# Optimization experiments

Measured on AMD Instinct MI355X. Metric: run time of the kernel, lower is better.

Reference implementation:

```python
"""One inference step of a 2-layer hybrid streaming encoder trunk (chunk size 64).

Layer 0 (mixer A): gated linear attention (GLA) with a low-rank data-dependent decay and a carried per-head state.
Layer 1 (mixer B): chunk-band softmax attention. Each frame reads its own chunk and the previous 8 chunks, with a learned per-head bias indexed by the clipped relative distance. Its K/V are produced once (YOCO style) from the residual stream after the last A layer and shared by every B layer.
Every layer is a macaron of half-step SwiGLU FFN, token mixer, half-step SwiGLU FFN. Each sub-layer is post-LayerNorm with DeepNorm residual scaling, x <- LN(alpha*x + gate*sublayer(mod(x))), and is modulated by adaLN shift/scale/gate computed from a per-sequence conditioning vector c.

Inputs (N_A = DEPTH//2 GLA layers, N_B = DEPTH - N_A band-attention layers, NB = min(512, PAST_LEN)):
  x_prompt (BATCH, SEQ, D_MODEL), x_sample (DEC_BATCH, DEC_SEQ, D_MODEL)
  state_gla (N_A, DEC_BATCH, 4, 256, 512)      carried GLA matrix state
  cache_band_k, cache_band_v (DEC_BATCH, NB, 16, 128)  newest shared K/V rows (positions PAST_LEN-NB..PAST_LEN-1)
  c_prompt (BATCH, D_MODEL), c_sample (DEC_BATCH, D_MODEL)
  followed by the weights.
Output tuple:
  y_prompt (BATCH, SEQ, D_MODEL)
  y_sample (DEC_BATCH, DEC_SEQ, D_MODEL)
  new_state_gla_prompt (N_A, BATCH, 4, 256, 512)       GLA state after the prompt frames
  new_state_gla_sample (N_A, DEC_BATCH, 4, 256, 512)   GLA state after the new frames
  new_band_k_prompt, new_band_v_prompt (BATCH, min(512, SEQ), 16, 128)  newest shared K/V rows of the prompt
  new_band_k_sample, new_band_v_sample (DEC_BATCH, DEC_SEQ, 16, 128)    shared K/V rows of the new frames
"""
import jax, jax.numpy as jnp
from jax import lax

D_MODEL = 2048
BATCH = 1
SEQ = 16384
DEPTH = 2
DEC_BATCH = 8
DEC_SEQ = 16
PAST_LEN = 2048

CHUNK = 64
N_LAYERS_A = DEPTH // 2
N_LAYERS_B = DEPTH - N_LAYERS_A
GLA_HEADS = 4
GLA_DK = D_MODEL // 2
GLA_DV = D_MODEL
GLA_HK = GLA_DK // GLA_HEADS
GLA_HV = GLA_DV // GLA_HEADS
GLA_GATE_RANK = 16
GLA_GATE_NORMALIZER = 16.0
GLA_BLOCK = CHUNK
ATT_HEADS = 16
ATT_HD = D_MODEL // ATT_HEADS
PAST_CHUNKS = 8
BAND_PAST = PAST_CHUNKS * CHUNK
BAND = BAND_PAST + CHUNK
MAX_REL = 256
N_REL = 2 * MAX_REL + 1
D_FF = 5504
ALPHA = (2 * DEPTH) ** 0.25
BETA = (8 * DEPTH) ** -0.25
ADA_SCALE = 0.5
LN_EPS = 1e-5
RMS_EPS = 1e-6
NEG = -1e30


def layer_norm(x, g, b):
    xf = x.astype(jnp.float32)
    mu = jnp.mean(xf, -1, keepdims=True)
    var = jnp.mean(jnp.square(xf - mu), -1, keepdims=True)
    return ((xf - mu) * lax.rsqrt(var + LN_EPS)).astype(x.dtype) * g + b


def modulate(x, shift, scale):
    return x * (1 + scale[:, None, :]) + shift[:, None, :]


def post_norm(x, y, gate, g, b):
    return layer_norm(ALPHA * x + (1 + gate)[:, None, :] * y, g, b)


def swiglu(h, w_up, w_down):
    a, u = jnp.split(h @ w_up, 2, axis=-1)
    return (jax.nn.silu(a) * u) @ w_down


def gla_chunked(q, k, v, log_a, s0):
    '''Per-token causal GLA recurrence S_t = diag(a_t) S_{t-1} + k_t v_t^T, o_t = q_t S_t,
    evaluated in blocks of GLA_BLOCK frames. q,k,log_a: (B,T,H,K); v: (B,T,H,V); s0: (B,H,K,V).'''
    B, T, H, K = q.shape
    V = v.shape[-1]
    L = GLA_BLOCK
    pad = (-T) % L
    f32 = jnp.float32
    if pad:
        pw = ((0, 0), (0, pad), (0, 0), (0, 0))
        q, k, v, log_a = (jnp.pad(t, pw) for t in (q, k, v, log_a))
    N = (T + pad) // L
    qf = q.astype(f32).reshape(B, N, L, H, K)
    kf = k.astype(f32).reshape(B, N, L, H, K)
    vf = v.astype(f32).reshape(B, N, L, H, V)
    b = jnp.cumsum(log_a.astype(f32).reshape(B, N, L, H, K), axis=2)
    b_last = b[:, :, -1:]
    q_t = qf * jnp.exp(b)
    k_t = kf * jnp.exp(-b)
    k_dec = kf * jnp.exp(b_last - b)
    causal = jnp.tril(jnp.ones((L, L), bool))
    scores = jnp.where(causal, jnp.einsum('bnihk,bnjhk->bnhij', q_t, k_t), 0.0)
    o_intra = jnp.einsum('bnhij,bnjhv->bnihv', scores, vf)
    decay = jnp.exp(b_last[:, :, 0])

    def step(S, xs):
        q_n, kd_n, v_n, dec_n = xs
        o = jnp.einsum('blhk,bhkv->blhv', q_n, S)
        S = dec_n[..., None] * S + jnp.einsum('blhk,blhv->bhkv', kd_n, v_n)
        return S, o

    xs = (jnp.moveaxis(q_t, 1, 0), jnp.moveaxis(k_dec, 1, 0), jnp.moveaxis(vf, 1, 0), jnp.moveaxis(decay, 1, 0))
    S, o_inter = lax.scan(step, s0.astype(f32), xs)
    o = (o_intra + jnp.moveaxis(o_inter, 0, 1)).reshape(B, N * L, H, V)[:, :T]
    return o.astype(v.dtype), S.astype(s0.dtype)


def gla_mixer(h, s0, w_in, w_gk2, b_gk, g_norm, w_out):
    B, T, _ = h.shape
    proj = h @ w_in
    cuts = [GLA_DK, 2 * GLA_DK, 2 * GLA_DK + GLA_DV, 2 * GLA_DK + 2 * GLA_DV]
    q, k, v, g, gk_low = jnp.split(proj, cuts, axis=-1)
    log_a = jax.nn.log_sigmoid((gk_low @ w_gk2 + b_gk).astype(jnp.float32)) / GLA_GATE_NORMALIZER
    q = q.reshape(B, T, GLA_HEADS, GLA_HK) * (GLA_HK ** -0.5)
    k = k.reshape(B, T, GLA_HEADS, GLA_HK)
    v = v.reshape(B, T, GLA_HEADS, GLA_HV)
    log_a = log_a.reshape(B, T, GLA_HEADS, GLA_HK)
    o, s_new = gla_chunked(q, k, v, log_a, s0)
    of = o.astype(jnp.float32)
    on = (of * lax.rsqrt(jnp.mean(jnp.square(of), -1, keepdims=True) + RMS_EPS)).astype(h.dtype) * g_norm
    o = on * jax.nn.silu(g.reshape(B, T, GLA_HEADS, GLA_HV))
    return o.reshape(B, T, GLA_DV) @ w_out, s_new


def rel_bias_matrix(table, n_q, n_k, offset):
    dist = offset + jnp.arange(n_q)[:, None] - jnp.arange(n_k)[None, :]
    idx = jnp.clip(dist, -MAX_REL, MAX_REL) + MAX_REL
    return table[:, idx].astype(jnp.float32)


def attend(q, k, v, bias, valid=None):
    s = jnp.einsum('bihd,bjhd->bhij', q, k).astype(jnp.float32) * (ATT_HD ** -0.5) + bias
    if valid is not None:
        s = jnp.where(valid, s, NEG)
    p = jax.nn.softmax(s, axis=-1).astype(v.dtype)
    return jnp.einsum('bhij,bjhd->bihd', p, v)


def band_attention_prompt(q, k, v, table):
    B, T, H, Dh = q.shape
    n_chunks = T // CHUNK
    pw = ((0, 0), (BAND_PAST, 0), (0, 0), (0, 0))
    kp, vp = jnp.pad(k, pw), jnp.pad(v, pw)
    bias = rel_bias_matrix(table, CHUNK, BAND, BAND_PAST)
    key_local = jnp.arange(BAND)

    def one_chunk(n):
        start = n * CHUNK
        qc = lax.dynamic_slice_in_dim(q, start, CHUNK, axis=1)
        kc = lax.dynamic_slice_in_dim(kp, start, BAND, axis=1)
        vc = lax.dynamic_slice_in_dim(vp, start, BAND, axis=1)
        valid = (start - BAND_PAST + key_local) >= 0
        return attend(qc, kc, vc, bias, valid)

    o = lax.map(one_chunk, jnp.arange(n_chunks))
    return jnp.moveaxis(o, 0, 1).reshape(B, T, H, Dh)


def band_attention_sample(q, k_new, v_new, past_k, past_v, table):
    n_past = past_k.shape[1]
    S = q.shape[1]
    k = jnp.concatenate([past_k, k_new], axis=1)
    v = jnp.concatenate([past_v, v_new], axis=1)
    bias = rel_bias_matrix(table, S, n_past + S, n_past)
    return attend(q, k, v, bias)


def shared_kv(x, cs, w_ada_kv, b_ada_kv, w_kv):
    B, T, _ = x.shape
    shift, scale = jnp.split(cs @ w_ada_kv + b_ada_kv, 2, axis=-1)
    k, v = jnp.split(modulate(x, shift, scale) @ w_kv, 2, axis=-1)
    return k.reshape(B, T, ATT_HEADS, ATT_HD), v.reshape(B, T, ATT_HEADS, ATT_HD)


def trunk(x, c, gla_s0, past_k, past_v, w_ada, b_ada, ln_g, ln_b, w_ffn_up, w_ffn_down,
          w_a_in, w_a_gk2, b_a_gk, g_a_norm, w_a_out, w_ada_kv, b_ada_kv, w_kv,
          w_b_q, rel_bias, w_b_out):
    B, T, D = x.shape
    cs = jax.nn.silu(c)
    gla_states = []
    k_sh = v_sh = None
    for l in range(DEPTH):
        if l == N_LAYERS_A:
            k_sh, v_sh = shared_kv(x, cs, w_ada_kv, b_ada_kv, w_kv)
        ada = (cs @ w_ada[l] + b_ada[l]).reshape(B, 3, 3, D)
        y = 0.5 * swiglu(modulate(x, ada[:, 0, 0], ada[:, 0, 1]), w_ffn_up[l, 0], w_ffn_down[l, 0])
        x = post_norm(x, y, ada[:, 0, 2], ln_g[l, 0], ln_b[l, 0])
        h = modulate(x, ada[:, 1, 0], ada[:, 1, 1])
        if l < N_LAYERS_A:
            y, s_new = gla_mixer(h, gla_s0[l], w_a_in[l], w_a_gk2[l], b_a_gk[l], g_a_norm[l], w_a_out[l])
            gla_states.append(s_new)
        else:
            j = l - N_LAYERS_A
            q = (h @ w_b_q[j]).reshape(B, T, ATT_HEADS, ATT_HD)
            if past_k is None:
                o = band_attention_prompt(q, k_sh, v_sh, rel_bias[j])
            else:
                o = band_attention_sample(q, k_sh, v_sh, past_k, past_v, rel_bias[j])
            y = o.reshape(B, T, D) @ w_b_out[j]
        x = post_norm(x, y, ada[:, 1, 2], ln_g[l, 1], ln_b[l, 1])
        y = 0.5 * swiglu(modulate(x, ada[:, 2, 0], ada[:, 2, 1]), w_ffn_up[l, 1], w_ffn_down[l, 1])
        x = post_norm(x, y, ada[:, 2, 2], ln_g[l, 2], ln_b[l, 2])
    return x, jnp.stack(gla_states), k_sh, v_sh


def setup_inputs(seed: int = 0) -> dict:
    key = jax.random.key(seed)
    ks = iter(jax.random.split(key, 40))

    def nrm(shape, s=1.0):
        return jax.random.normal(next(ks), shape, jnp.float32) * s

    D = D_MODEL
    n_band = min(BAND_PAST, PAST_LEN)
    inv_d = D ** -0.5
    w_a_in = jnp.concatenate([
        nrm((N_LAYERS_A, D, 2 * GLA_DK), inv_d),
        nrm((N_LAYERS_A, D, GLA_DV), inv_d * BETA),
        nrm((N_LAYERS_A, D, GLA_DV + GLA_GATE_RANK), inv_d)], axis=-1)
    w_kv = jnp.concatenate([nrm((D, D), inv_d), nrm((D, D), inv_d * BETA)], axis=-1)
    return {
        'x_prompt': nrm((BATCH, SEQ, D)),
        'x_sample': nrm((DEC_BATCH, DEC_SEQ, D)),
        'state_gla': nrm((N_LAYERS_A, DEC_BATCH, GLA_HEADS, GLA_HK, GLA_HV)),
        'cache_band_k': nrm((DEC_BATCH, n_band, ATT_HEADS, ATT_HD)),
        'cache_band_v': nrm((DEC_BATCH, n_band, ATT_HEADS, ATT_HD)),
        'c_prompt': nrm((BATCH, D)),
        'c_sample': nrm((DEC_BATCH, D)),
        'w_ada': nrm((DEPTH, D, 9 * D), ADA_SCALE * inv_d),
        'b_ada': nrm((DEPTH, 9 * D), 0.02),
        'ln_g': 1.0 + nrm((DEPTH, 3, D), 0.02),
        'ln_b': nrm((DEPTH, 3, D), 0.02),
        'w_ffn_up': nrm((DEPTH, 2, D, 2 * D_FF), inv_d),
        'w_ffn_down': nrm((DEPTH, 2, D_FF, D), D_FF ** -0.5 * BETA),
        'w_a_in': w_a_in,
        'w_a_gk2': nrm((N_LAYERS_A, GLA_GATE_RANK, GLA_DK), GLA_GATE_RANK ** -0.5),
        'b_a_gk': nrm((N_LAYERS_A, GLA_DK), 0.1),
        'g_a_norm': 1.0 + nrm((N_LAYERS_A, GLA_HV), 0.02),
        'w_a_out': nrm((N_LAYERS_A, GLA_DV, D), GLA_DV ** -0.5 * BETA),
        'w_ada_kv': nrm((D, 2 * D), ADA_SCALE * inv_d),
        'b_ada_kv': nrm((2 * D,), 0.02),
        'w_kv': w_kv,
        'w_b_q': nrm((N_LAYERS_B, D, D), inv_d),
        'rel_bias': nrm((N_LAYERS_B, ATT_HEADS, N_REL), 0.5),
        'w_b_out': nrm((N_LAYERS_B, D, D), inv_d * BETA),
    }


def reference(x_prompt, x_sample, state_gla, cache_band_k, cache_band_v, c_prompt, c_sample,
              w_ada, b_ada, ln_g, ln_b, w_ffn_up, w_ffn_down, w_a_in, w_a_gk2, b_a_gk,
              g_a_norm, w_a_out, w_ada_kv, b_ada_kv, w_kv, w_b_q, rel_bias, w_b_out):
    gla_zero = jnp.zeros((N_LAYERS_A, x_prompt.shape[0], GLA_HEADS, GLA_HK, GLA_HV), state_gla.dtype)
    y_prompt, s_gla_p, k_p, v_p = trunk(
        x_prompt, c_prompt, gla_zero, None, None, w_ada, b_ada, ln_g, ln_b, w_ffn_up, w_ffn_down,
        w_a_in, w_a_gk2, b_a_gk, g_a_norm, w_a_out, w_ada_kv, b_ada_kv, w_kv, w_b_q, rel_bias, w_b_out)
    y_sample, s_gla_s, k_s, v_s = trunk(
        x_sample, c_sample, state_gla, cache_band_k, cache_band_v, w_ada, b_ada, ln_g, ln_b,
        w_ffn_up, w_ffn_down, w_a_in, w_a_gk2, b_a_gk, g_a_norm, w_a_out, w_ada_kv, b_ada_kv,
        w_kv, w_b_q, rel_bias, w_b_out)
    n_keep = min(BAND_PAST, x_prompt.shape[1])
    k_p_new = k_p[:, -n_keep:]
    v_p_new = v_p[:, -n_keep:]
    return (y_prompt, y_sample, s_gla_p, s_gla_s, k_p_new, v_p_new, k_s, v_s)
```

## Files before the change

kernel.hip:

```cpp
#include <hip/hip_runtime.h>
#include <cstdio>
#include <cstdint>
#ifndef PG8_ALIGN_EPI
#define PG8_ALIGN_EPI true
#endif
#ifndef PG8_WGM
#define PG8_WGM 4
#endif
#ifndef PG8_SP2
#define PG8_SP2 true
#endif
constexpr int NWAVES = 8;
constexpr int D = 2048, TP = 16384, NSR = 128, MR = 16512, MP = 16640, FF = 5504, FF2 = 11008;
constexpr int NCH = 264;
constexpr int ADA_LD = 40960;
constexpr float LN_EPS = 1e-5f, RMS_EPS = 1e-6f;
constexpr size_t O_YP = 0, O_YS = 33554432, O_SP = 33816576, O_SS = 34340864, O_KP = 38535168, O_VP = 39583744, O_KS = 40632320, O_VS = 40894464;
constexpr size_t MiB = 1u << 20;
constexpr size_t WS_CTL = 0, CTL_ZERO_BYTES = 1 * MiB;
constexpr size_t WS_ADA = 1 * MiB;
constexpr size_t SZ_WUP = (size_t)FF2 * D * 2, SZ_WDN = (size_t)D * FF * 2, SZ_SQ = (size_t)D * D * 2;
constexpr size_t WS_WUP = 3 * MiB;
constexpr size_t WS_WDN = WS_WUP + 4 * SZ_WUP;
constexpr size_t WS_WAN = WS_WDN + 4 * SZ_WDN;
constexpr size_t WS_WAV = WS_WAN + (size_t)4352 * D * 2;
constexpr size_t WS_WAO = WS_WAV + SZ_SQ;
constexpr size_t WS_WK = WS_WAO + SZ_SQ, WS_WV = WS_WK + SZ_SQ, WS_WQ = WS_WV + SZ_SQ, WS_WBO = WS_WQ + SZ_SQ;
constexpr size_t WS_VTC = WS_WBO + SZ_SQ;
constexpr size_t SZ_F32ACT = (size_t)MP * D * 4, SZ_B16ACT = (size_t)MP * D * 2;
constexpr size_t WS_ZSP = WS_VTC + (size_t)8 * 2048 * 512 * 2;
constexpr size_t WS_XS = WS_ZSP + (size_t)21 * 128 * D * 4;
constexpr size_t WS_STAT = WS_XS + (size_t)128 * D * 4;
constexpr size_t WS_XA = WS_STAT + (size_t)TP * 2 * 4;
constexpr size_t WS_ZB0 = WS_XA, WS_ZB1 = WS_XA + SZ_B16ACT;
constexpr size_t WS_Z = WS_XA + SZ_F32ACT;
constexpr size_t WS_H = WS_Z + SZ_F32ACT;
constexpr size_t WS_H2 = WS_H + SZ_B16ACT;
constexpr size_t WS_R1 = WS_H2 + SZ_B16ACT;
constexpr size_t WS_HID = WS_R1;
constexpr size_t SZ_HID = (size_t)MP * FF * 2;
constexpr size_t WS_QG = WS_R1, WS_KG = WS_QG + (size_t)MP * 1024 * 2, WS_GG = WS_KG + (size_t)MP * 1024 * 2, WS_VTG = WS_GG + SZ_B16ACT;
constexpr size_t WS_GKL = WS_VTG + SZ_B16ACT;
constexpr size_t WS_QT = WS_GKL + (size_t)MP * 16 * 4;
constexpr size_t SZ_QT = (size_t)NCH * 4 * 64 * 256 * 2;
constexpr size_t WS_KDT = WS_QT + SZ_QT;
constexpr size_t WS_P = WS_KDT + SZ_QT;
constexpr size_t WS_DEC = WS_P + (size_t)NCH * 4 * 64 * 64 * 2;
constexpr size_t WS_UT = WS_DEC + (size_t)NCH * 4 * 256 * 4;
constexpr size_t WS_GLA_END = WS_UT + (size_t)NCH * 4 * 512 * 256 * 2;
constexpr size_t WS_KB = WS_R1 + ((SZ_HID + 255) / 256) * 256;
constexpr size_t WS_VTB = WS_KB + SZ_B16ACT;
constexpr size_t WS_ATT_END = WS_VTB + SZ_B16ACT;
constexpr size_t WS_END = WS_GLA_END > WS_ATT_END ? WS_GLA_END : WS_ATT_END;
static_assert(WS_END <= (size_t)1442840576, "d_ws map exceeds the guaranteed workspace (4 x largest input)");
static_assert(WS_WUP % 256 == 0 && WS_WDN % 256 == 0 && WS_XA % 256 == 0 && WS_R1 % 256 == 0 && WS_KB % 256 == 0 && WS_QT % 256 == 0 && WS_UT % 256 == 0 && WS_P % 256 == 0 && WS_DEC % 256 == 0, "alignment");
constexpr int CW_BAR = 4096, CW_WORK = 2048;
constexpr int RING_BYTES = 131072, LDS_BYTES = 147456, LDSCTL_OFF = LDS_BYTES - 512, MISC_OFF = LDSCTL_OFF + 320;

struct Args { const float* in[24]; float* out; unsigned char* ws; };
typedef const __attribute__((address_space(4))) Args* ArgsP;
__device__ __forceinline__ int fresh_tid() { int t; asm volatile("v_mov_b32 %0, %1" : "=v"(t) : "v"(threadIdx.x)); return t; }
#ifndef WT_STORES
#define WT_STORES 0
#endif
template <class V> __device__ __forceinline__ void st16_wt(void* p, const V& v) {
    static_assert(sizeof(V) == 16, "st16_wt stores 16 bytes");
#if WT_STORES
    asm volatile("global_store_dwordx4 %0, %1, off sc1\n\ts_nop 2" :: "v"(p), "v"(v) : "memory");
#else
    *(V*)p = v;
#endif
}
#define GAS __attribute__((address_space(1)))
#define LAS __attribute__((address_space(3)))
typedef unsigned short bf16;
typedef unsigned v4u __attribute__((ext_vector_type(4)));
typedef unsigned v2u __attribute__((ext_vector_type(2)));
typedef float f32x4 __attribute__((ext_vector_type(4)));
typedef float f32x2v __attribute__((ext_vector_type(2)));
typedef short bf16x8 __attribute__((ext_vector_type(8)));
typedef short s16x4 __attribute__((ext_vector_type(4)));
#define LDS_WAIT() asm volatile("s_waitcnt lgkmcnt(0)" ::: "memory")
#define VM_WAIT() asm volatile("s_waitcnt vmcnt(0)" ::: "memory")
__device__ __forceinline__ unsigned f2bf(float f) { unsigned u = __builtin_bit_cast(unsigned, f); return (u + 0x7fffu + ((u >> 16) & 1u)) >> 16; }
typedef __bf16 bf16x2_t __attribute__((ext_vector_type(2)));
__device__ __forceinline__ unsigned pk2(float lo, float hi) { const f32x2v v = {lo, hi}; const bf16x2_t b = __builtin_convertvector(v, bf16x2_t); return __builtin_bit_cast(unsigned, b); }
__device__ __forceinline__ float bf2f(unsigned short b) { return __builtin_bit_cast(float, ((unsigned)b) << 16); }
__device__ __forceinline__ float wave_sum(float v) {
#pragma unroll
    for (int o = 1; o < 64; o <<= 1) v += __shfl_xor(v, o);
    return v;
}
__device__ __forceinline__ void swap16(float& a, float& b) { asm("s_nop 1\n\tv_permlane16_swap_b32 %0, %1" : "+v"(a), "+v"(b)); }
__device__ __forceinline__ void swap32(float& a, float& b) { asm("s_nop 1\n\tv_permlane32_swap_b32 %0, %1" : "+v"(a), "+v"(b)); }
__device__ __forceinline__ float rows_max(float x) { float a = x, b = x; swap16(a, b); float t = fmaxf(a, b); a = t; b = t; swap32(a, b); return fmaxf(a, b); }
__device__ __forceinline__ float rows_sum(float x) { float a = x, b = x; swap16(a, b); float t = a + b; a = t; b = t; swap32(a, b); return a + b; }
__device__ __forceinline__ float silu(float a) { return a / (1.0f + __expf(-a)); }
#define MFMA16(a, b, c) __builtin_amdgcn_mfma_f32_16x16x32_bf16((a), (b), (c), 0, 0, 0)
constexpr int FFc = 5504;
__device__ __forceinline__ int tr_nmap(int kind, int n, int coff) {
    if (kind == 1) {
        const int pn = n >> 8, bj = (n >> 7) & 1, wc = (n >> 5) & 3, fq = (n >> 3) & 3, nn = (n >> 2) & 1, i = n & 3;
        return nn * FFc + 128 * pn + 32 * wc + 16 * bj + 4 * fq + i;
    }
    if (kind == 3) {
        if (n < 2048) return n;
        if (n < 4096) return 4096 + (n - 2048);
        if (n < 4112) return 6144 + (n - 4096);
        return -1;
    }
    return n + coff;
}
__device__ __forceinline__ int tr_kmap(int kind, int k) {
    if (kind == 2) return (k & ~31) | (((k >> 2) & 1) << 4) | (((k >> 3) & 3) << 2) | (k & 3);
    return k;
}
constexpr int I_UP = 256 * 43, I_DN = 688 * 8, I_AN = 256 * 17, I_SQ = 256 * 8, I_CV = 64 * 8;
constexpr int CV_B1 = I_UP;
constexpr int CV_B2 = CV_B1 + I_DN + I_AN + 2 * I_SQ + I_UP + I_DN;
constexpr int CV_B3 = CV_B2 + 2 * I_SQ + I_UP + I_DN + 2 * I_SQ;
constexpr int CV_END = CV_B3 + I_UP + I_DN + 8 * I_CV;
__device__ __forceinline__ void cv_item(ArgsP a, int it, int lane) {
    const float* W; unsigned char* ws = a->ws; bf16* WT; int ldw, ldt, nblk, kind = 0, coff = 0; int r = it;
#define CV_UP(m) { W = a->in[11] + (size_t)(m) * 2048 * 11008; ldw = 11008; ldt = 2048; nblk = 43; kind = 1; WT = (bf16*)(ws + WS_WUP + (size_t)(m) * SZ_WUP); }
#define CV_DN(m) { W = a->in[12] + (size_t)(m) * 5504 * 2048; ldw = 2048; ldt = 5504; nblk = 8; kind = 2; WT = (bf16*)(ws + WS_WDN + (size_t)(m) * SZ_WDN); }
#define CV_SQ(src, ld, co, dst) { W = (src); ldw = (ld); ldt = 2048; nblk = 8; coff = (co); WT = (bf16*)(ws + (dst)); }
    if (r < I_UP) CV_UP(0)
    else if ((r -= I_UP) < I_DN) CV_DN(0)
    else if ((r -= I_DN) < I_AN) { W = a->in[13]; ldw = 6160; ldt = 2048; nblk = 17; kind = 3; WT = (bf16*)(ws + WS_WAN); }
    else if ((r -= I_AN) < I_SQ) CV_SQ(a->in[13], 6160, 2048, WS_WAV)
    else if ((r -= I_SQ) < I_SQ) CV_SQ(a->in[17], 2048, 0, WS_WAO)
    else if ((r -= I_SQ) < I_UP) CV_UP(1)
    else if ((r -= I_UP) < I_DN) CV_DN(1)
    else if ((r -= I_DN) < I_SQ) CV_SQ(a->in[20], 4096, 0, WS_WK)
    else if ((r -= I_SQ) < I_SQ) CV_SQ(a->in[20], 4096, 2048, WS_WV)
    else if ((r -= I_SQ) < I_UP) CV_UP(2)
    else if ((r -= I_UP) < I_DN) CV_DN(2)
    else if ((r -= I_DN) < I_SQ) CV_SQ(a->in[21], 2048, 0, WS_WQ)
    else if ((r -= I_SQ) < I_SQ) CV_SQ(a->in[23], 2048, 0, WS_WBO)
    else if ((r -= I_SQ) < I_UP) CV_UP(3)
    else if ((r -= I_UP) < I_DN) CV_DN(3)
    else { r -= I_DN; const int b = r / I_CV; r -= b * I_CV; W = a->in[4] + (size_t)b * 512 * 2048; ldw = 2048; ldt = 512; nblk = 8; WT = (bf16*)(ws + WS_VTC + (size_t)b * 2048 * 512 * 2); }
#undef CV_UP
#undef CV_DN
#undef CV_SQ
    const int kb = r / nblk, nb = r - kb * nblk, k0 = 8 * kb, nrow = 256 * nb + 4 * lane;
    const int col = tr_nmap(kind, nrow, coff);
    f32x4 v[8];
#pragma unroll
    for (int e = 0; e < 8; ++e) { v[e] = (f32x4){0.f, 0.f, 0.f, 0.f}; if (col >= 0) v[e] = __builtin_nontemporal_load((const f32x4*)(W + (size_t)tr_kmap(kind, k0 + e) * ldw + col)); }
#pragma unroll
    for (int j = 0; j < 4; ++j) {
        const v4u o = {pk2(v[0][j], v[1][j]), pk2(v[2][j], v[3][j]), pk2(v[4][j], v[5][j]), pk2(v[6][j], v[7][j])};
        *(v4u*)(WT + (size_t)(nrow + j) * ldt + k0) = o; }
}
__device__ __forceinline__ void cv_gap(ArgsP a, int lo, int hi, int g, int per, bool flush, int gw, int NGW, int lane) {
    for (int j = 0; flush || j < per; ++j) {
        const int it = lo + (g * per + j) * NGW + gw;
        if (it >= hi) break;
        cv_item(a, it, lane);
    }
}
namespace pg8 {
#define PG8_LAS __attribute__((address_space(3)))
typedef unsigned short bf16_t;
typedef short bf16x8 __attribute__((ext_vector_type(8)));
typedef float f32x4 __attribute__((ext_vector_type(4)));
typedef unsigned u32x4 __attribute__((ext_vector_type(4)));
constexpr int BM = 256, BK = 64, HALF = 128, HTB = HALF * BK * 2  , STAGE_BYTES = 8 * HTB, NXCD = 8, WGM = PG8_WGM;

__host__ __device__ __forceinline__ int lds_byte(int r, int c) { const int st = (r >> 4) * 2 + (c >> 5), rr = r & 15, cc = c & 31, ob = rr * 64 + cc * 2; return st * 1024 + (ob ^ (((ob >> 9) & 1) << 5)); }
__host__ __device__ __forceinline__ void stage_rc(int b, int& R, int& C) { const int st = b / 1024, sb = b % 1024, swz = sb ^ (((sb >> 9) & 1) << 5); R = (st >> 1) * 16 + swz / 64; C = (st & 1) * 32 + (swz % 64) / 2; }
__host__ __device__ __forceinline__ int perm32(int rho) { const int n = rho >> 4, i = rho & 15; return 8 * (i >> 2) + 4 * n + (i & 3); }

struct Unit { int pm, pn; };
struct Gemm { const bf16_t* A; const bf16_t* Bt; int M, N, K; };

struct StaticOrder {
    int nM, nN, nwg, G, c;
    __host__ __device__ void init(int M, int N, int G_, int c_) { nM = M / BM; nN = N / BM; nwg = nM * nN; G = G_; c = c_; }
    __host__ __device__ bool next(int i, Unit& u) const {
        const long L = (long)i * G + c; if (L >= nwg) return false;
        int wgid = (int)L; { const int q = nwg / NXCD, r = nwg % NXCD, xcd = wgid % NXCD, off = wgid / NXCD; wgid = (xcd < r ? xcd * (q + 1) : r * (q + 1) + (xcd - r) * q) + off; }
        const int nig = WGM * nN, gid = wgid / nig, fm = gid * WGM, gsz = (nM - fm) < WGM ? (nM - fm) : WGM;
        u.pm = fm + ((wgid % nig) % gsz); u.pn = (wgid % nig) / gsz; return true;
    }
    __device__ __forceinline__ void a_ready(const Unit&) const {}
    __device__ __forceinline__ void done(const Unit&) const {}
};

__device__ __forceinline__ unsigned cvt_pk_bf16(float lo, float hi) { unsigned r; asm volatile("v_cvt_pk_bf16_f32 %0, %1, %2" : "=v"(r) : "v"(lo), "v"(hi)); return r; }
constexpr int E_D = 2048, E_TP = 16384, E_MR = 16512, E_MP = 16640, E_FF = 5504, E_ADA_LD = 40960;
typedef float f32x2 __attribute__((ext_vector_type(2)));
constexpr float E_ALPHA = 1.41421356237309515f;
__device__ __forceinline__ float silu_f(float a) { return a * __builtin_amdgcn_rcpf(1.0f + __expf(-a)); }
struct UnitX { int g, pm, pn, kt0, nkt; };
template <int NM0, int NN0, int NM1, int NN1, int NM2, int NN2, int NPCS, int PCS_NN, int NKT>
struct SegOrder {
    int G, c;
    static constexpr int C0 = NM0 * NN0, C1 = NM1 * NN1, C2 = NM2 * NN2, CP = NPCS * PCS_NN, TOT = C0 + C1 + C2 + CP;
    __device__ __forceinline__ bool next(int i, UnitX& u) const {
        int L = i * G + c; if (L >= TOT) return false;
        int g = 0, nM = NM0, nN = NN0; bool piece = false;
        if (L >= C0) { L -= C0; g = 1; nM = NM1; nN = NN1;
            if (L >= C1) { L -= C1; g = 2; nM = NM2; nN = NN2;
                if (L >= C2) { L -= C2; g = 3; piece = true; nM = 1; nN = 1; } } }
        constexpr int PNN = PCS_NN > 0 ? PCS_NN : 1;
        const int pc = L / PNN, ppn = L - pc * PNN;
        const int nwg = nM * nN;
        int wgid = piece ? 0 : L; { const int q = nwg / NXCD, r = nwg % NXCD, xcd = wgid % NXCD, off = wgid / NXCD; wgid = (xcd < r ? xcd * (q + 1) : r * (q + 1) + (xcd - r) * q) + off; }
        const int nig = WGM * nN, gid = wgid / nig, fm = gid * WGM, gsz = (nM - fm) < WGM ? (nM - fm) : WGM;
        const int pm_n = fm + ((wgid % nig) % gsz), pn_n = (wgid % nig) / gsz;
        u.g = g; u.pm = piece ? 64 : pm_n; u.pn = piece ? ppn : pn_n; u.kt0 = piece ? 4 * pc : 0; u.nkt = piece ? ((pc == NPCS - 1) ? NKT - 4 * (NPCS - 1) : 4) : NKT;
        return true;
    }
};
__device__ __forceinline__ void epi_up(const f32x4 (&acc)[2][2][4][2], const UnitX& u, int wr, int wc, int fr, int fq, bf16_t* Hd) {
    const int row0 = u.pm * BM + wr * 64 + fr, p0 = u.pn * 128 + wc * 32 + 8 * fq;
#pragma unroll
    for (int ai = 0; ai < 2; ++ai)
#pragma unroll
        for (int m = 0; m < 4; ++m) {
            const int row = row0 + ai * HALF + m * 16;
            const f32x4 a0 = acc[ai][0][m][0], u0 = acc[ai][0][m][1], a1 = acc[ai][1][m][0], u1 = acc[ai][1][m][1];
            u32x4 w;
            w.x = cvt_pk_bf16(silu_f(a0[0]) * u0[0], silu_f(a0[1]) * u0[1]); w.y = cvt_pk_bf16(silu_f(a0[2]) * u0[2], silu_f(a0[3]) * u0[3]);
            w.z = cvt_pk_bf16(silu_f(a1[0]) * u1[0], silu_f(a1[1]) * u1[1]); w.w = cvt_pk_bf16(silu_f(a1[2]) * u1[2], silu_f(a1[3]) * u1[3]);
            st16_wt(Hd + (size_t)row * E_FF + p0, w);
        }
}
template <int XMODE, int OUTF32>
__device__ __forceinline__ void epi_res(const f32x4 (&acc)[2][2][4][2], const UnitX& u, int wr, int wc, int fr, int fq, const void* xsrc, const float* stat, const float* lg, const float* lb, void* zdst, const float* gate, float s) {
    const int row0 = u.pm * BM + wr * 64 + fr, col0 = u.pn * BM + wc * 32 + 8 * fq;
    f32x4 g1[2][2], ag[2][2], ab[2][2];
#pragma unroll
    for (int bj = 0; bj < 2; ++bj)
#pragma unroll
        for (int n = 0; n < 2; ++n) { const int c = col0 + bj * HALF + 4 * n; g1[bj][n] = (*(const f32x4*)(gate + c) + 1.0f) * s;
            if (XMODE) { ag[bj][n] = *(const f32x4*)(lg + c) * E_ALPHA; ab[bj][n] = *(const f32x4*)(lb + c) * E_ALPHA; } }
#pragma unroll
    for (int ai = 0; ai < 2; ++ai)
#pragma unroll
        for (int m = 0; m < 4; ++m) {
            const int row = row0 + ai * HALF + m * 16; const size_t ro = (size_t)row * E_D;
            float mu = 0.f, rs = 1.f; if (XMODE) { const f32x2 st = *(const f32x2*)(stat + 2 * (size_t)row); mu = st.x; rs = st.y; }
#pragma unroll
            for (int bj = 0; bj < 2; ++bj) { const int c = col0 + bj * HALF;
                f32x4 z0, z1;
                if (XMODE) { const u32x4 w = *(const u32x4*)((const bf16_t*)xsrc + ro + c);
                    const f32x4 t0 = {__uint_as_float(w.x << 16), __uint_as_float(w.x & 0xffff0000u), __uint_as_float(w.y << 16), __uint_as_float(w.y & 0xffff0000u)};
                    const f32x4 t1 = {__uint_as_float(w.z << 16), __uint_as_float(w.z & 0xffff0000u), __uint_as_float(w.w << 16), __uint_as_float(w.w & 0xffff0000u)};
                    z0 = (t0 - mu) * rs * ag[bj][0] + ab[bj][0] + g1[bj][0] * acc[ai][bj][m][0];
                    z1 = (t1 - mu) * rs * ag[bj][1] + ab[bj][1] + g1[bj][1] * acc[ai][bj][m][1];
                } else { const f32x4 x0 = *(const f32x4*)((const float*)xsrc + ro + c), x1 = *(const f32x4*)((const float*)xsrc + ro + c + 4);
                    z0 = x0 * E_ALPHA + g1[bj][0] * acc[ai][bj][m][0]; z1 = x1 * E_ALPHA + g1[bj][1] * acc[ai][bj][m][1]; }
                if (OUTF32) { *(f32x4*)((float*)zdst + ro + c) = z0; *(f32x4*)((float*)zdst + ro + c + 4) = z1; }
                else { u32x4 w; w.x = cvt_pk_bf16(z0[0], z0[1]); w.y = cvt_pk_bf16(z0[2], z0[3]); w.z = cvt_pk_bf16(z1[0], z1[1]); w.w = cvt_pk_bf16(z1[2], z1[3]); st16_wt((bf16_t*)zdst + ro + c, w); }
            }
            asm volatile("" ::: "memory");
        }
}
__device__ __forceinline__ void epi_part(const f32x4 (&acc)[2][2][4][2], const UnitX& u, int wr, int wc, int fr, int fq, float* ZSP) {
    const int r0 = wr * 64 + fr, col0 = u.pn * BM + wc * 32 + 8 * fq; float* base = ZSP + (size_t)(u.kt0 >> 2) * 128 * E_D;
#pragma unroll
    for (int m = 0; m < 4; ++m) {
        float* zr = base + (size_t)(r0 + m * 16) * E_D;
#pragma unroll
        for (int bj = 0; bj < 2; ++bj)
#pragma unroll
            for (int n = 0; n < 2; ++n) st16_wt(zr + col0 + bj * HALF + 4 * n, acc[0][bj][m][n]);
    }
}
__device__ __forceinline__ void epi_b16(const f32x4 (&acc)[2][2][4][2], const UnitX& u, int wr, int wc, int fr, int fq, bf16_t* O, int ldc, int colt, float sc) {
    const int row0 = u.pm * BM + wr * 64 + fr, col0 = colt + wc * 32 + 8 * fq;
#pragma unroll
    for (int ai = 0; ai < 2; ++ai)
#pragma unroll
        for (int m = 0; m < 4; ++m) {
            const int row = row0 + ai * HALF + m * 16;
#pragma unroll
            for (int bj = 0; bj < 2; ++bj) {
                const f32x4 v0 = acc[ai][bj][m][0] * sc, v1 = acc[ai][bj][m][1] * sc;
                u32x4 w; w.x = cvt_pk_bf16(v0[0], v0[1]); w.y = cvt_pk_bf16(v0[2], v0[3]); w.z = cvt_pk_bf16(v1[0], v1[1]); w.w = cvt_pk_bf16(v1[2], v1[3]);
                st16_wt(O + (size_t)row * ldc + col0 + bj * HALF, w);
            }
        }
}
__device__ __forceinline__ void epi_kout(const f32x4 (&acc)[2][2][4][2], const UnitX& u, int wr, int wc, int fr, int fq, float* fp, int fdelta) {
    if (u.pm < 62) return;
    const int row0 = u.pm * BM + wr * 64 + fr, col0 = u.pn * BM + wc * 32 + 8 * fq;
#pragma unroll
    for (int ai = 0; ai < 2; ++ai)
#pragma unroll
        for (int m = 0; m < 4; ++m) {
            const int row = row0 + ai * HALF + m * 16;
            if (row < E_MR) {
                float* dst = fp + (row < E_TP ? (size_t)(row - (E_TP - 512)) * E_D : (size_t)fdelta + (size_t)(row - E_TP) * E_D);
#pragma unroll
                for (int bj = 0; bj < 2; ++bj) { *(f32x4*)(dst + col0 + bj * HALF) = acc[ai][bj][m][0]; *(f32x4*)(dst + col0 + bj * HALF + 4) = acc[ai][bj][m][1]; }
            }
        }
}
__device__ __forceinline__ void epi_vout(const f32x4 (&acc)[2][2][4][2], const UnitX& u, int wr, int wc, int fr, int fq, float* fp, int fdelta) {
    if (u.pn < 62) return;
    const int row0 = u.pm * BM + wr * 64 + fr, col0 = u.pn * BM + wc * 32 + 8 * fq;
#pragma unroll
    for (int ai = 0; ai < 2; ++ai)
#pragma unroll
        for (int m = 0; m < 4; ++m) {
            const int row = row0 + ai * HALF + m * 16;
#pragma unroll
            for (int bj = 0; bj < 2; ++bj)
#pragma unroll
                for (int j = 0; j < 8; ++j) { const int t = col0 + bj * HALF + j; const float v = j < 4 ? acc[ai][bj][m][0][j & 3] : acc[ai][bj][m][1][j & 3];
                    if (t < E_MR) fp[(t < E_TP ? (size_t)(t - (E_TP - 512)) * E_D : (size_t)fdelta + (size_t)(t - E_TP) * E_D) + row] = v; }
        }
}
#define OPS_AP ArgsP ap = a; asm volatile("" : "+s"(ap))
template <size_t WOFF, int CVLO, int CVHI, int CVPER> struct OpsUp {
    static constexpr int KROW = E_D; ArgsP a; int G;
    __device__ __forceinline__ void gap(int ui, bool last, int tid) const { if (CVHI > CVLO) { OPS_AP; cv_gap(ap, CVLO, CVHI, ui, CVPER, last, (int)blockIdx.x * 8 + (tid >> 6), G * 8, tid & 63); } }
    __device__ __forceinline__ const char* abase(int) const { return (const char*)(a->ws + WS_H); }
    __device__ __forceinline__ const char* bbase(int) const { return (const char*)(a->ws + WOFF); }
    __device__ __forceinline__ void operator()(const f32x4 (&acc)[2][2][4][2], const UnitX& u, int wr, int wc, int fr, int fq) const { OPS_AP; epi_up(acc, u, wr, wc, fr, fq, (bf16_t*)(ap->ws + WS_HID)); }
};
template <size_t AOFF, size_t WOFF, int KR, int SUB, int GOFF, int SHALF> struct OpsRes {
    static constexpr int KROW = KR; ArgsP a; int G;
    __device__ __forceinline__ void gap(int, bool, int) const {}
    __device__ __forceinline__ const char* abase(int) const { return (const char*)(a->ws + AOFF); }
    __device__ __forceinline__ const char* bbase(int) const { return (const char*)(a->ws + WOFF); }
    __device__ __forceinline__ void operator()(const f32x4 (&acc)[2][2][4][2], const UnitX& u, int wr, int wc, int fr, int fq) const { OPS_AP;
        if (u.g == 0) {
            const void* xsrc = SUB == 0 ? (const void*)ap->in[0] : (const void*)(ap->ws + (((SUB - 1) & 1) ? WS_ZB1 : WS_ZB0));
            void* zdst = (void*)(ap->ws + ((SUB & 1) ? WS_ZB1 : WS_ZB0));
            constexpr int PS = SUB > 0 ? SUB - 1 : 0;
            epi_res<(SUB > 0), 0>(acc, u, wr, wc, fr, fq, xsrc, (const float*)(ap->ws + WS_STAT), ap->in[9] + PS * E_D, ap->in[10] + PS * E_D, zdst, (const float*)(ap->ws + WS_ADA) + GOFF, SHALF ? 0.5f : 1.0f);
        } else epi_part(acc, u, wr, wc, fr, fq, (float*)(ap->ws + WS_ZSP)); }
};
struct OpsAin {
    static constexpr int KROW = E_D; ArgsP a; int G;
    __device__ __forceinline__ void gap(int, bool, int) const {}
    __device__ __forceinline__ const char* abase(int g) const { return (const char*)(a->ws + (g == 0 ? WS_H : WS_WAV)); }
    __device__ __forceinline__ const char* bbase(int g) const { return (const char*)(a->ws + (g == 0 ? WS_WAN : WS_H)); }
    __device__ __forceinline__ void operator()(const f32x4 (&acc)[2][2][4][2], const UnitX& u, int wr, int wc, int fr, int fq) const { OPS_AP;
        if (u.g == 1) { epi_b16(acc, u, wr, wc, fr, fq, (bf16_t*)(ap->ws + WS_VTG), E_MP, u.pn * BM, 1.0f); return; }
        const int pn = u.pn;
        if (pn < 4) epi_b16(acc, u, wr, wc, fr, fq, (bf16_t*)(ap->ws + WS_QG), 1024, pn * BM, 0.0625f);
        else if (pn < 8) epi_b16(acc, u, wr, wc, fr, fq, (bf16_t*)(ap->ws + WS_KG), 1024, (pn - 4) * BM, 1.0f);
        else if (pn < 16) epi_b16(acc, u, wr, wc, fr, fq, (bf16_t*)(ap->ws + WS_GG), 2048, (pn - 8) * BM, 1.0f);
        else if (wc == 0 && fq < 2) { float* GKL = (float*)(ap->ws + WS_GKL); const int row0 = u.pm * BM + wr * 64 + fr;
#pragma unroll
            for (int ai = 0; ai < 2; ++ai)
#pragma unroll
                for (int m = 0; m < 4; ++m) { float* dst = GKL + (size_t)(row0 + ai * HALF + m * 16) * 16 + 8 * fq; *(f32x4*)dst = acc[ai][0][m][0]; *(f32x4*)(dst + 4) = acc[ai][0][m][1]; } }
    }
};
template <size_t WUPOFF, int CVLO, int CVHI, int CVPER> struct OpsKVUp {
    static constexpr int KROW = E_D; ArgsP a; int G;
    __device__ __forceinline__ void gap(int ui, bool last, int tid) const { if (CVHI > CVLO) { OPS_AP; cv_gap(ap, CVLO, CVHI, ui, CVPER, last, (int)blockIdx.x * 8 + (tid >> 6), G * 8, tid & 63); } }
    __device__ __forceinline__ const char* abase(int g) const { return (const char*)(a->ws + (g == 0 ? WS_H2 : (g == 1 ? WS_WV : WS_H))); }
    __device__ __forceinline__ const char* bbase(int g) const { return (const char*)(a->ws + (g == 0 ? WS_WK : (g == 1 ? WS_H2 : WUPOFF))); }
    __device__ __forceinline__ void operator()(const f32x4 (&acc)[2][2][4][2], const UnitX& u, int wr, int wc, int fr, int fq) const { OPS_AP;
        if (u.g == 2) epi_up(acc, u, wr, wc, fr, fq, (bf16_t*)(ap->ws + WS_HID));
        else if (u.g == 0) { epi_b16(acc, u, wr, wc, fr, fq, (bf16_t*)(ap->ws + WS_KB), E_D, u.pn * BM, 1.0f); epi_kout(acc, u, wr, wc, fr, fq, ap->out + O_KP, (int)(O_KS - O_KP)); }
        else { epi_b16(acc, u, wr, wc, fr, fq, (bf16_t*)(ap->ws + WS_VTB), E_MP, u.pn * BM, 1.0f); epi_vout(acc, u, wr, wc, fr, fq, ap->out + O_VP, (int)(O_VS - O_VP)); } }
};
struct OpsQ {
    static constexpr int KROW = E_D; ArgsP a; int G;
    __device__ __forceinline__ void gap(int, bool, int) const {}
    __device__ __forceinline__ const char* abase(int) const { return (const char*)(a->ws + WS_H); }
    __device__ __forceinline__ const char* bbase(int) const { return (const char*)(a->ws + WS_WQ); }
    __device__ __forceinline__ void operator()(const f32x4 (&acc)[2][2][4][2], const UnitX& u, int wr, int wc, int fr, int fq) const { OPS_AP;
        if (u.g == 0) epi_b16(acc, u, wr, wc, fr, fq, (bf16_t*)(ap->ws + WS_H2), E_D, u.pn * BM, 1.0f);
        else epi_part(acc, u, wr, wc, fr, fq, (float*)(ap->ws + WS_ZSP)); }
};
template <class Ops, class Sched>
__device__ __forceinline__ void gemm_phase2(PG8_LAS unsigned char* lds, const Sched& S, const Ops& E, const bool skip_epi = false) {
    constexpr bool ALIGN_EPI = PG8_ALIGN_EPI, SP2 = PG8_SP2;
    const int tid = fresh_tid(), wid = __builtin_amdgcn_readfirstlane(tid >> 6), lane = tid & 63, wr = wid >> 2, wc = wid & 3, fr = lane & 15, fq = lane >> 4;
    constexpr int K = Ops::KROW;
    unsigned voffA[2], voffB[2];
#pragma unroll
    for (int i = 0; i < 2; ++i) { int R, C; stage_rc(tid * 16 + i * 8192, R, C); const int Rb = (R & ~31) + perm32(R & 31);
        voffA[i] = (unsigned)(R * K + C) * 2u; voffB[i] = (unsigned)(Rb * K + C) * 2u; }
    const size_t kstep = (size_t)(BK * 2);
    const size_t hstep = (size_t)HALF * K * 2;
    const size_t tstep = 2 * hstep;
    const unsigned ldsw = (unsigned)wid * 1024u;
    const int aoff = lds_byte(wr * 64 + fr, fq * 8), boff = lds_byte(wc * 32 + fr, fq * 8);
#define PG8_SA(b, h) (((b) * 2 + (h)) * HTB)
#define PG8_SB(b, h) ((4 + (b) * 2 + (h)) * HTB)
#define PG8_STAGE(bufoff, gbase, voff) do { _Pragma("unroll") for (int _i = 0; _i < 2; ++_i) \
        __builtin_amdgcn_global_load_lds((const unsigned*)((const char*)(gbase) + (voff)[_i]), (PG8_LAS unsigned*)(lds + (bufoff) + ldsw + _i * 8192), 16, 0, 0); } while (0)
#define PG8_LDA(dst, b, h) do { _Pragma("unroll") for (int m = 0; m < 4; ++m) _Pragma("unroll") for (int k = 0; k < 2; ++k) dst[m][k] = *(const PG8_LAS bf16x8*)(lds + PG8_SA(b, h) + aoff + m * 2048 + k * 1024); } while (0)
#define PG8_LDB(dst, b, h) do { _Pragma("unroll") for (int n = 0; n < 2; ++n) _Pragma("unroll") for (int k = 0; k < 2; ++k) dst[n][k] = *(const PG8_LAS bf16x8*)(lds + PG8_SB(b, h) + boff + n * 2048 + k * 1024); } while (0)
#define PG8_MMA(ai, bj, At, Bt) do { __builtin_amdgcn_s_setprio(1); _Pragma("unroll") for (int m = 0; m < 4; ++m) _Pragma("unroll") for (int n = 0; n < 2; ++n) _Pragma("unroll") for (int k = 0; k < 2; ++k) \
        acc[ai][bj][m][n] = __builtin_amdgcn_mfma_f32_16x16x32_bf16(Bt[n][k], At[m][k], acc[ai][bj][m][n], 0, 0, 0); __builtin_amdgcn_s_setprio(0); } while (0)
#define PG8_WAIT_V(n) asm volatile("s_waitcnt vmcnt(" #n ")" ::: "memory")
#define PG8_WAIT_L(n) asm volatile("s_waitcnt lgkmcnt(" #n ")" ::: "memory")
#define PG8_BAR __builtin_amdgcn_s_barrier()
#define PG8_SCHED __builtin_amdgcn_sched_barrier(0)
    UnitX cur, nxt; int ui = 0;
    if (!S.next(0, cur)) return;
    f32x4 acc[2][2][4][2];
#pragma unroll
    for (int a = 0; a < 2; ++a)
#pragma unroll
        for (int b = 0; b < 2; ++b)
#pragma unroll
            for (int m = 0; m < 4; ++m)
#pragma unroll
                for (int n = 0; n < 2; ++n) acc[a][b][m][n] = (f32x4){0.f, 0.f, 0.f, 0.f};
    bf16x8 At[4][2], B0[2][2], B1[2][2];
    const char* cA = E.abase(cur.g) + (size_t)cur.pm * tstep + (size_t)cur.kt0 * kstep; const char* cB = E.bbase(cur.g) + (size_t)cur.pn * tstep + (size_t)cur.kt0 * kstep;
    if constexpr (SP2) {
        PG8_STAGE(PG8_SB(0, 0), cB, voffB); PG8_STAGE(PG8_SB(0, 1), cB + hstep, voffB); PG8_STAGE(PG8_SA(0, 0), cA, voffA); PG8_STAGE(PG8_SA(0, 1), cA + hstep, voffA);
        if (wr == 1) PG8_BAR;
        PG8_WAIT_V(2); PG8_BAR;
        PG8_STAGE(PG8_SB(1, 0), cB + kstep, voffB); PG8_STAGE(PG8_SA(1, 0), cA + kstep, voffA); PG8_STAGE(PG8_SB(1, 1), cB + hstep + kstep, voffB);
        PG8_WAIT_V(6); PG8_BAR;
    } else {
        PG8_STAGE(PG8_SB(0, 0), cB, voffB); PG8_STAGE(PG8_SA(0, 0), cA, voffA); PG8_STAGE(PG8_SB(0, 1), cB + hstep, voffB); PG8_STAGE(PG8_SA(0, 1), cA + hstep, voffA);
        if (wr == 1) PG8_BAR;
        PG8_WAIT_V(4); PG8_BAR;
        PG8_STAGE(PG8_SB(1, 0), cB + kstep, voffB); PG8_STAGE(PG8_SA(1, 0), cA + kstep, voffA); PG8_STAGE(PG8_SB(1, 1), cB + hstep + kstep, voffB);
        PG8_WAIT_V(6); PG8_BAR;
    }
    for (;;) {
        const bool has_next = S.next(ui + 1, nxt);
        const char* nA = cA; const char* nB = cB; if (has_next) { nA = E.abase(nxt.g) + (size_t)nxt.pm * tstep + (size_t)nxt.kt0 * kstep; nB = E.bbase(nxt.g) + (size_t)nxt.pn * tstep + (size_t)nxt.kt0 * kstep; }
        const int nt = cur.nkt;
        for (int t = 0; t < nt; t += 2) {
            const bool last = (t == nt - 2);
            const char* a1 = cA + (size_t)(t + 1) * kstep;
            const char* a2 = last ? nA : cA + (size_t)(t + 2) * kstep; const char* b2 = last ? nB : cB + (size_t)(t + 2) * kstep;
            const char* a3 = a2 + kstep; const char* b3 = b2 + kstep;
            if constexpr (SP2) {
            PG8_LDB(B0, 0, 0); PG8_LDB(B1, 0, 1); PG8_SCHED; PG8_LDA(At, 0, 0); PG8_STAGE(PG8_SA(1, 1), a1 + hstep, voffA);
            PG8_WAIT_V(8); PG8_WAIT_L(0); PG8_BAR; PG8_MMA(0, 0, At, B0); PG8_MMA(0, 1, At, B1); PG8_BAR; PG8_SCHED;
            PG8_LDA(At, 0, 1); PG8_STAGE(PG8_SB(0, 0), b2, voffB); PG8_STAGE(PG8_SB(0, 1), b2 + hstep, voffB); PG8_STAGE(PG8_SA(0, 0), a2, voffA);
            PG8_WAIT_V(8); PG8_WAIT_L(0); PG8_BAR; PG8_MMA(1, 0, At, B0); PG8_MMA(1, 1, At, B1); PG8_BAR; PG8_SCHED;
            PG8_LDB(B0, 1, 0); PG8_LDB(B1, 1, 1); PG8_SCHED; PG8_LDA(At, 1, 0); PG8_STAGE(PG8_SA(0, 1), a2 + hstep, voffA);
            PG8_WAIT_V(8); PG8_WAIT_L(0); PG8_BAR; PG8_MMA(0, 0, At, B0); PG8_MMA(0, 1, At, B1); PG8_BAR; PG8_SCHED;
            PG8_LDA(At, 1, 1); PG8_STAGE(PG8_SB(1, 0), b3, voffB); PG8_STAGE(PG8_SB(1, 1), b3 + hstep, voffB); PG8_STAGE(PG8_SA(1, 0), a3, voffA);
            PG8_WAIT_V(8); PG8_WAIT_L(0); PG8_BAR; PG8_MMA(1, 0, At, B0); PG8_MMA(1, 1, At, B1); PG8_BAR; PG8_SCHED;
            } else {
            PG8_LDB(B0, 0, 0); PG8_SCHED; PG8_LDA(At, 0, 0); PG8_STAGE(PG8_SA(1, 1), a1 + hstep, voffA);
            PG8_WAIT_L(8); PG8_BAR; PG8_WAIT_L(0); PG8_MMA(0, 0, At, B0); PG8_BAR; PG8_SCHED;
            PG8_LDB(B1, 0, 1); PG8_STAGE(PG8_SB(0, 0), b2, voffB);
            PG8_BAR; PG8_WAIT_L(0); PG8_MMA(0, 1, At, B1); PG8_BAR;
            PG8_LDA(At, 0, 1); PG8_STAGE(PG8_SA(0, 0), a2, voffA);
            PG8_BAR; PG8_WAIT_L(0); PG8_MMA(1, 0, At, B0); PG8_BAR; PG8_SCHED;
            PG8_STAGE(PG8_SB(0, 1), b2 + hstep, voffB);
            PG8_WAIT_V(6); PG8_BAR; PG8_MMA(1, 1, At, B1); PG8_BAR;
            PG8_LDB(B0, 1, 0); PG8_SCHED; PG8_LDA(At, 1, 0); PG8_STAGE(PG8_SA(0, 1), a2 + hstep, voffA);
            PG8_WAIT_L(8); PG8_BAR; PG8_WAIT_L(0); PG8_MMA(0, 0, At, B0); PG8_BAR; PG8_SCHED;
            PG8_LDB(B1, 1, 1); PG8_STAGE(PG8_SB(1, 0), b3, voffB);
            PG8_BAR; PG8_WAIT_L(0); PG8_MMA(0, 1, At, B1); PG8_BAR;
            PG8_LDA(At, 1, 1); PG8_STAGE(PG8_SA(1, 0), a3, voffA);
            PG8_BAR; PG8_WAIT_L(0); PG8_MMA(1, 0, At, B0); PG8_BAR; PG8_SCHED;
            PG8_STAGE(PG8_SB(1, 1), b3 + hstep, voffB);
            PG8_WAIT_V(6); PG8_BAR; PG8_MMA(1, 1, At, B1); PG8_BAR;
            }
        }
        if constexpr (ALIGN_EPI) { if (wr == 0) PG8_BAR; }
        { int tid2; asm volatile("v_mov_b32 %0, %1" : "=v"(tid2) : "v"(tid));
            if (!skip_epi) E(acc, cur, wr, wc, tid2 & 15, (tid2 >> 4) & 3);
            else { _Pragma("unroll") for (int a_ = 0; a_ < 2; ++a_) _Pragma("unroll") for (int b_ = 0; b_ < 2; ++b_) _Pragma("unroll") for (int m_ = 0; m_ < 4; ++m_) _Pragma("unroll") for (int n_ = 0; n_ < 2; ++n_) asm volatile("" :: "v"(acc[a_][b_][m_][n_])); } }
        E.gap(ui, !has_next, tid);
        if (!has_next) break;
#pragma unroll
        for (int a = 0; a < 2; ++a)
#pragma unroll
            for (int b = 0; b < 2; ++b)
#pragma unroll
                for (int m = 0; m < 4; ++m)
#pragma unroll
                    for (int n = 0; n < 2; ++n) acc[a][b][m][n] = (f32x4){0.f, 0.f, 0.f, 0.f};
        cur = nxt; cA = nA; cB = nB; ++ui;
        if constexpr (ALIGN_EPI) { if (wr == 1) PG8_BAR; }
    }
    PG8_WAIT_V(0);
    if constexpr (!ALIGN_EPI) { if (wr == 0) PG8_BAR; }
    PG8_BAR;
#undef PG8_SA
#undef PG8_SB
#undef PG8_STAGE
#undef PG8_LDA
#undef PG8_LDB
#undef PG8_MMA
#undef PG8_WAIT_V
#undef PG8_WAIT_L
#undef PG8_BAR
#undef PG8_SCHED
}
}
#define XB_TMO      128
#define XB_XCNT(j)  (256  + 64 * (j))
#define XB_XSUB(j)  (1280 + 64 * (j))
#define XB_XGEN(j)  (2304 + 64 * (j))
#define XB_TOP      3328
#define XB_TOPGEN   3392
#define XCD_BAR_WORDS 3456
#define XB_SPIN_CAP (1u << 18)

__device__ __forceinline__ unsigned xb_ld(unsigned* p)              { return __hip_atomic_load(p, __ATOMIC_RELAXED, __HIP_MEMORY_SCOPE_AGENT); }
__device__ __forceinline__ unsigned xb_add(unsigned* p, unsigned v) { return __hip_atomic_fetch_add(p, v, __ATOMIC_RELAXED, __HIP_MEMORY_SCOPE_AGENT); }
__device__ __forceinline__ unsigned xb_xcc_id() { return (unsigned)__builtin_amdgcn_s_getreg((3 << 11) | 20) & 0xFu; }
#define XB_SPIN(cond, bar) do { unsigned _sp = 0; while (cond) { __builtin_amdgcn_s_sleep(1); \
    if ((++_sp & 255u) == 0u) { if (xb_ld(&(bar)[XB_TMO])) break; if (_sp > XB_SPIN_CAP) { atomicAdd(&(bar)[XB_TMO], 1u); break; } } } } while (0)

struct XcdBarrier {
    unsigned* bar; unsigned x;
    volatile LAS unsigned* st;
};

__device__ __forceinline__ XcdBarrier xcd_barrier_post(unsigned* bar, volatile LAS unsigned* st) {
    XcdBarrier b; b.bar = bar; b.x = xb_xcc_id(); b.st = st;
    if (threadIdx.x == 0) (void)xb_add(&bar[XB_XCNT(b.x)], 1u);
    return b;
}
__device__ __forceinline__ void xcd_barrier_complete(unsigned* bar, unsigned x, unsigned& nloc, unsigned& nx) {
    const unsigned G = gridDim.x * gridDim.y * gridDim.z;
    unsigned sum, cnt, mine, sp = 0u;
    for (;;) {
        sum = 0u; cnt = 0u; mine = 0u;
#pragma unroll
        for (unsigned j = 0; j < 16; ++j) { const unsigned c = xb_ld(&bar[XB_XCNT(j)]); sum += c; cnt += (c > 0u) ? 1u : 0u; mine = (j == x) ? c : mine; }
        if (sum == G) break;
        __builtin_amdgcn_s_sleep(1);
        if ((++sp & 255u) == 0u) { if (xb_ld(&bar[XB_TMO])) break; if (sp > XB_SPIN_CAP) { atomicAdd(&bar[XB_TMO], 1u); break; } }
    }
    nloc = mine > 0u ? mine : 1u; nx = cnt > 0u ? cnt : 1u;
}

__device__ __forceinline__ void xcd_barrier(const XcdBarrier& b) {
    asm volatile("s_waitcnt vmcnt(0)" ::: "memory");
    __syncthreads();
    if (threadIdx.x == 0) {
        unsigned* bar = b.bar;
        __builtin_amdgcn_s_waitcnt(0);
        unsigned nloc = b.st[0], nx = b.st[1];
        if (nloc == 0u) { xcd_barrier_complete(bar, b.x, nloc, nx); b.st[0] = nloc; b.st[1] = nx; }
        const unsigned old = xb_add(&bar[XB_XSUB(b.x)], 1u);
        const unsigned gen = old / nloc;
        if (old + 1u == (gen + 1u) * nloc) {
            __builtin_amdgcn_fence(__ATOMIC_RELEASE, "agent");
            asm volatile("s_waitcnt vmcnt(0)" ::: "memory");
            const unsigned og = xb_add(&bar[XB_TOP], 1u);
            const unsigned tg = og / nx;
            if (og + 1u == (tg + 1u) * nx) xb_add(&bar[XB_TOPGEN], 1u);
            else XB_SPIN(xb_ld(&bar[XB_TOPGEN]) == tg, bar);
            __builtin_amdgcn_fence(__ATOMIC_ACQUIRE, "agent");
            xb_add(&bar[XB_XGEN(b.x)], 1u);
            asm volatile("s_waitcnt vmcnt(0)" ::: "memory");
        } else {
            XB_SPIN(xb_ld(&bar[XB_XGEN(b.x)]) == gen, bar);
            __builtin_amdgcn_fence(__ATOMIC_ACQUIRE, "agent");
            asm volatile("s_waitcnt vmcnt(0)" ::: "memory");
        }
    }
    __syncthreads();
}
#ifndef ADA_DBN
#define ADA_DBN 16
#endif
#ifndef CV_KPAIR
#define CV_KPAIR 1
#endif
#ifndef ADA_DB
#define ADA_DB 1
#endif
#ifndef ADA_ILV
#define ADA_ILV 0
#endif
#ifndef ADA_UNR
#define ADA_UNR 8
#endif
#ifndef LN_SPRE
#define LN_SPRE 0
#endif
#ifndef LN_SREP
#define LN_SREP 1
#endif
#ifndef G2_SPLIT
#define G2_SPLIT 1
#endif
struct Frame {
    LAS unsigned char* lds;
    int vcu, G;
    ArgsP a;
};
#define F_IN(i) (F.a->in[i])
#define F_WS (F.a->ws)
#define F_OUT (F.a->out)
#define F_ADA ((float*)(F.a->ws + WS_ADA))
#define IN_XP 0
#define IN_XS 1
#define IN_STATE 2
#define IN_CK 3
#define IN_CV 4
#define IN_CP 5
#define IN_CS 6
#define IN_WADA 7
#define IN_BADA 8
#define IN_LNG 9
#define IN_LNB 10
#define IN_WUP 11
#define IN_WDN 12
#define IN_WAIN 13
#define IN_WGK2 14
#define IN_BGK 15
#define IN_GNORM 16
#define IN_WAOUT 17
#define IN_WADAKV 18
#define IN_BADAKV 19
#define IN_WKV 20
#define IN_WBQ 21
#define IN_REL 22
#define IN_WBO 23

struct TrItem { const float* W; bf16* WT; int ldw, ldt, kind, coff, k0, n0; };
__device__ __forceinline__ void tr_load(const TrItem& t, float (&v)[32], int lane) {
    const int nn = lane & 31; const int col = tr_nmap(t.kind, t.n0 + nn, t.coff);
#pragma unroll
    for (int i = 0; i < 32; ++i) { const int kk = 2 * i + (lane >> 5); v[i] = 0.f; if (col >= 0) v[i] = t.W[(size_t)tr_kmap(t.kind, t.k0 + kk) * t.ldw + col]; }
}
__device__ __forceinline__ void tr_store(const TrItem& t, const float (&v)[32], LAS float* scr, int lane) {
    const int nn = lane & 31;
#pragma unroll
    for (int i = 0; i < 32; ++i) { const int kk = 2 * i + (lane >> 5); scr[kk * 33 + nn] = v[i]; }
    LDS_WAIT(); asm volatile("" ::: "memory");
    const int c = lane & 7;
#pragma unroll
    for (int j = 0; j < 4; ++j) { const int n = (lane >> 3) + 8 * j; const LAS float* s = scr + (8 * c) * 33 + n;
        v4u o; o.x = pk2(s[0 * 33], s[1 * 33]); o.y = pk2(s[2 * 33], s[3 * 33]); o.z = pk2(s[4 * 33], s[5 * 33]); o.w = pk2(s[6 * 33], s[7 * 33]);
        st16_wt(t.WT + (size_t)(t.n0 + n) * t.ldt + t.k0 + 8 * c, o); }
    LDS_WAIT(); asm volatile("" ::: "memory");
}
__device__ __forceinline__ void p0_convert(Frame& F) {
    const int tid_ = fresh_tid(), lane_ = tid_ & 63, wave_ = __builtin_amdgcn_readfirstlane(tid_ >> 6); (void)lane_; (void)wave_;
    LAS float* scr = (LAS float*)(F.lds + wave_ * 16384);
    const int gw = F.vcu * NWAVES + wave_, NGW = F.G * NWAVES;
    constexpr int I_UP = 32 * 344, I_DN = 86 * 64, I_AN = 32 * 136, I_SQ = 32 * 64, I_CV = 8 * 64;
    constexpr int NITEMS = 4 * I_UP + 4 * I_DN + I_AN + 6 * I_SQ + 8 * I_CV;
    auto decode = [&](int it, TrItem& t) {
        unsigned char* ws = F_WS; int r = it; int nblk; t.kind = 0; t.coff = 0;
        if (r < 4 * I_UP) { const int m = r / I_UP; r -= m * I_UP; t.W = F_IN(IN_WUP) + (size_t)m * D * FF2; t.ldw = FF2; t.ldt = D; nblk = 344; t.kind = 1; t.WT = (bf16*)(ws + WS_WUP + (size_t)m * SZ_WUP); }
        else if ((r -= 4 * I_UP) < 4 * I_DN) { const int m = r / I_DN; r -= m * I_DN; t.W = F_IN(IN_WDN) + (size_t)m * FF * D; t.ldw = D; t.ldt = FF; nblk = 64; t.kind = 2; t.WT = (bf16*)(ws + WS_WDN + (size_t)m * SZ_WDN); }
        else if ((r -= 4 * I_DN) < I_AN) { t.W = F_IN(IN_WAIN); t.ldw = 6160; t.ldt = D; nblk = 136; t.kind = 3; t.WT = (bf16*)(ws + WS_WAN); }
        else if ((r -= I_AN) < I_SQ) { t.W = F_IN(IN_WAIN); t.ldw = 6160; t.ldt = D; nblk = 64; t.coff = 2048; t.WT = (bf16*)(ws + WS_WAV); }
        else if ((r -= I_SQ) < I_SQ) { t.W = F_IN(IN_WAOUT); t.ldw = D; t.ldt = D; nblk = 64; t.WT = (bf16*)(ws + WS_WAO); }
        else if ((r -= I_SQ) < I_SQ) { t.W = F_IN(IN_WKV); t.ldw = 2 * D; t.ldt = D; nblk = 64; t.WT = (bf16*)(ws + WS_WK); }
        else if ((r -= I_SQ) < I_SQ) { t.W = F_IN(IN_WKV); t.ldw = 2 * D; t.ldt = D; nblk = 64; t.coff = D; t.WT = (bf16*)(ws + WS_WV); }
        else if ((r -= I_SQ) < I_SQ) { t.W = F_IN(IN_WBQ); t.ldw = D; t.ldt = D; nblk = 64; t.WT = (bf16*)(ws + WS_WQ); }
        else if ((r -= I_SQ) < I_SQ) { t.W = F_IN(IN_WBO); t.ldw = D; t.ldt = D; nblk = 64; t.WT = (bf16*)(ws + WS_WBO); }
        else { r -= I_SQ; const int b = r / I_CV; r -= b * I_CV; t.W = F_IN(IN_CV) + (size_t)b * 512 * D; t.ldw = D; t.ldt = 512; nblk = 64; t.WT = (bf16*)(ws + WS_VTC + (size_t)b * 2048 * 512 * 2); }
#if CV_KPAIR
        const int gsh_ = (CV_KPAIR == 2 && t.kind != 2) ? 2 : 1;
        const int q_ = r >> gsh_, kq_ = q_ / nblk; const int kb = (kq_ << gsh_) + (r & ((1 << gsh_) - 1)); t.k0 = 64 * kb; t.n0 = 32 * (q_ - kq_ * nblk);
#else
        const int kb = r / nblk; t.k0 = 64 * kb; t.n0 = 32 * (r - kb * nblk);
#endif
    };
    TrItem ta, tb; float va[32], vb[32];
    int it = gw;
    if (it < NITEMS) { decode(it, ta); tr_load(ta, va, lane_); }
    while (it < NITEMS) {
        const int i1 = it + NGW, i2 = it + 2 * NGW;
        if (i1 < NITEMS) { decode(i1, tb); tr_load(tb, vb, lane_); }
        tr_store(ta, va, scr, lane_);
        if (i1 >= NITEMS) break;
        if (i2 < NITEMS) { decode(i2, ta); tr_load(ta, va, lane_); }
        tr_store(tb, vb, scr, lane_);
        it = i2;
    }
}
__device__ __forceinline__ void p0_ada(Frame& F) {
    const int tid_ = fresh_tid(), lane_ = tid_ & 63, wave_ = __builtin_amdgcn_readfirstlane(tid_ >> 6); (void)lane_; (void)wave_;
    LAS float* cs = (LAS float*)F.lds;
    LAS float* red = (LAS float*)(F.lds + 73728);
    const int NIT = 256;
    if (F.vcu >= NIT) return;
    for (int i = tid_; i < 9 * D; i += NWAVES * 64) { const int ci = i >> 11, k = i & 2047; const float c = ci == 0 ? F_IN(IN_CP)[k] : F_IN(IN_CS)[(size_t)(ci - 1) * D + k]; cs[i] = silu(c); }
    __syncthreads();
    for (int it = F.vcu; it < NIT; it += F.G) {
        const int mat = it < 115 ? 0 : (it < 230 ? 1 : 2); const int j = it - mat * 115;
        const float* W = mat < 2 ? F_IN(IN_WADA) + (size_t)mat * D * 18432 : F_IN(IN_WADAKV); const int ldw = mat < 2 ? 18432 : 4096;
        const float* bias = mat < 2 ? F_IN(IN_BADA) + (size_t)mat * 18432 : F_IN(IN_BADAKV);
        const int start4 = mat < 2 ? (j < 8 ? 41 * j : 328 + 40 * (j - 8)) : (j < 10 ? 40 * j : 400 + 39 * (j - 10));
        const int n4 = mat < 2 ? (j < 8 ? 41 : 40) : (j < 10 ? 40 : 39);
        const int c0 = 4 * start4, ncol = 4 * n4, ocol = mat * 18432 + c0;
        const bool on = lane_ < n4;
        f32x4 acc[9];
#pragma unroll
        for (int ci = 0; ci < 9; ++ci) acc[ci] = (f32x4){0.f, 0.f, 0.f, 0.f};
#if ADA_ILV
        const float* wp = W + (size_t)wave_ * ldw + c0 + 4 * (on ? lane_ : 0);
#else
        const float* wp = W + (size_t)(wave_ * 256) * ldw + c0 + 4 * (on ? lane_ : 0);
#endif
#if ADA_DB
#define ADA_LOAD(R, kb_) do { _Pragma("unroll") for (int k = 0; k < ADA_DBN; ++k) R[k] = *(const f32x4*)(wp + (size_t)((kb_) + k) * (ADA_ILV ? 8 : 1) * ldw); } while (0)
#define ADA_ACC(R, kb_) do { _Pragma("unroll") for (int k = 0; k < ADA_DBN; ++k) { _Pragma("unroll") for (int ci = 0; ci < 9; ++ci) { const float c = cs[ci * D + (ADA_ILV ? 8 * ((kb_) + k) + wave_ : wave_ * 256 + (kb_) + k)]; acc[ci] += R[k] * c; } \
            asm volatile("" ::: "memory"); } } while (0)
        f32x4 wa[ADA_DBN], wb[ADA_DBN];
        ADA_LOAD(wa, 0);
#pragma unroll 1
        for (int kb = 0; kb < 256; kb += 2 * ADA_DBN) {
            ADA_LOAD(wb, kb + ADA_DBN);
            ADA_ACC(wa, kb);
            ADA_LOAD(wa, kb + 2 * ADA_DBN < 256 ? kb + 2 * ADA_DBN : 256 - ADA_DBN);
            ADA_ACC(wb, kb + ADA_DBN);
        }
#undef ADA_LOAD
#undef ADA_ACC
#else
#pragma unroll 1
        for (int kb = 0; kb < 256; kb += ADA_UNR) {
            f32x4 wv[ADA_UNR];
#pragma unroll
            for (int k = 0; k < ADA_UNR; ++k) wv[k] = *(const f32x4*)(wp + (size_t)(kb + k) * (ADA_ILV ? 8 : 1) * ldw);
#pragma unroll
            for (int k = 0; k < ADA_UNR; ++k) {
#pragma unroll
                for (int ci = 0; ci < 9; ++ci) { const float c = cs[ci * D + (ADA_ILV ? 8 * (kb + k) + wave_ : wave_ * 256 + kb + k)]; acc[ci] += wv[k] * c; }
                asm volatile("" ::: "memory");
            }
        }
#endif
        if (on) {
#pragma unroll
            for (int ci = 0; ci < 9; ++ci) *(LAS f32x4*)(red + (wave_ * 9 + ci) * 164 + 4 * lane_) = acc[ci];
        }
        __syncthreads();
        for (int o = tid_; o < 9 * 164; o += NWAVES * 64) { const int ci = o / 164, c = o - ci * 164;
            if (c < ncol) { float s = bias[c0 + c];
#pragma unroll
                for (int w = 0; w < 8; ++w) s += red[(w * 9 + ci) * 164 + c];
                F_ADA[(size_t)ci * ADA_LD + ocol + c] = s; } }
        __syncthreads();
    }
}
constexpr __host__ __device__ int ada_off(int l, int s, int kind) { return l * 18432 + s * 6144 + kind * 2048; }
constexpr int ADA_KV_SHIFT = 36864, ADA_KV_SCALE = 36864 + 2048;
__device__ __forceinline__ void mod0_phase(Frame& F) {
    const int tid_ = fresh_tid(), lane_ = tid_ & 63, wave_ = __builtin_amdgcn_readfirstlane(tid_ >> 6); (void)lane_; (void)wave_;
    const int gw = F.vcu * NWAVES + wave_, NGW = F.G * NWAVES;
    bf16* H = (bf16*)(F_WS + WS_H);
    const int osh = ada_off(0, 0, 0), osc = ada_off(0, 0, 1);
    for (int row = gw; row < MP; row += NGW) {
        v2u* hr = (v2u*)(H + (size_t)row * D) + lane_;
        if (row >= MR) {
#pragma unroll
            for (int j = 0; j < 8; ++j) hr[64 * j] = (v2u){0u, 0u};
            continue;
        }
        const int ci = row < TP ? 0 : 1 + ((row - TP) >> 4);
        const float* xr = row < TP ? F_IN(IN_XP) + (size_t)row * D : F_IN(IN_XS) + (size_t)(row - TP) * D;
        const f32x4* x4 = (const f32x4*)xr + lane_; const f32x4* sh4 = (const f32x4*)(F_ADA + (size_t)ci * ADA_LD + osh) + lane_; const f32x4* sc4 = (const f32x4*)(F_ADA + (size_t)ci * ADA_LD + osc) + lane_;
#pragma unroll
        for (int j = 0; j < 8; ++j) { const f32x4 x = x4[64 * j], sh = sh4[64 * j], sc = sc4[64 * j]; const f32x4 h = x * (sc + 1.0f) + sh;
            hr[64 * j] = (v2u){pk2(h.x, h.y), pk2(h.z, h.w)}; }
    }
}
template <int SUB>
__device__ __forceinline__ void ln_phase(Frame& F, int osh1, int osc1, bf16* H1, int osh2, int osc2, bf16* H2o, int goff, float gs, int npcs) {
    const int tid_ = fresh_tid(), lane_ = tid_ & 63, wave_ = __builtin_amdgcn_readfirstlane(tid_ >> 6); (void)lane_; (void)wave_;
    const int gw = F.vcu * NWAVES + wave_, NGW = F.G * NWAVES;
    constexpr bool LAST = SUB == 5;
    const float* g = F_IN(IN_LNG) + SUB * D; const float* b = F_IN(IN_LNB) + SUB * D;
    auto finish = [&](int row, int ci, f32x4 (&v)[8], float* xo, bool stat) {
        float s = 0.f;
#pragma unroll
        for (int j = 0; j < 8; ++j) s += (v[j].x + v[j].y) + (v[j].z + v[j].w);
        const float mean = wave_sum(s) * (1.0f / D); float s2 = 0.f;
#pragma unroll
        for (int j = 0; j < 8; ++j) { v[j] = v[j] - mean; s2 += (v[j].x * v[j].x + v[j].y * v[j].y) + (v[j].z * v[j].z + v[j].w * v[j].w); }
        const float rstd = 1.0f / sqrtf(wave_sum(s2) * (1.0f / D) + LN_EPS);
        if (stat && lane_ == 0) *(f32x2v*)((float*)(F_WS + WS_STAT) + 2 * (size_t)row) = (f32x2v){mean, rstd};
#pragma unroll
        for (int j = 0; j < 4; ++j) { const int c = 8 * lane_ + 512 * j;
            v[2 * j] = v[2 * j] * rstd * *(const f32x4*)(g + c) + *(const f32x4*)(b + c); v[2 * j + 1] = v[2 * j + 1] * rstd * *(const f32x4*)(g + c + 4) + *(const f32x4*)(b + c + 4);
            if (xo) { *(f32x4*)(xo + c) = v[2 * j]; *(f32x4*)(xo + c + 4) = v[2 * j + 1]; } }
        const float* ar = F_ADA + (size_t)ci * ADA_LD;
        if (H1) {
#pragma unroll
            for (int j = 0; j < 4; ++j) { const int c = 8 * lane_ + 512 * j;
                const f32x4 h0 = v[2 * j] * (*(const f32x4*)(ar + osc1 + c) + 1.0f) + *(const f32x4*)(ar + osh1 + c), h1 = v[2 * j + 1] * (*(const f32x4*)(ar + osc1 + c + 4) + 1.0f) + *(const f32x4*)(ar + osh1 + c + 4);
                st16_wt(H1 + (size_t)row * D + c, (v4u){pk2(h0.x, h0.y), pk2(h0.z, h0.w), pk2(h1.x, h1.y), pk2(h1.z, h1.w)}); } }
        if (H2o) {
#pragma unroll
            for (int j = 0; j < 4; ++j) { const int c = 8 * lane_ + 512 * j;
                const f32x4 h0 = v[2 * j] * (*(const f32x4*)(ar + osc2 + c) + 1.0f) + *(const f32x4*)(ar + osh2 + c), h1 = v[2 * j + 1] * (*(const f32x4*)(ar + osc2 + c + 4) + 1.0f) + *(const f32x4*)(ar + osh2 + c + 4);
                st16_wt(H2o + (size_t)row * D + c, (v4u){pk2(h0.x, h0.y), pk2(h0.z, h0.w), pk2(h1.x, h1.y), pk2(h1.z, h1.w)}); } }
    };
    f32x4 t[21], xv = {0.f, 0.f, 0.f, 0.f}, gv = {0.f, 0.f, 0.f, 0.f};
#pragma unroll
    for (int pc = 0; pc < 21; ++pc) t[pc] = (f32x4){0.f, 0.f, 0.f, 0.f};
    if (LN_SPRE && F.vcu < 128) {
        const int r = F.vcu, c0 = 256 * wave_ + 4 * lane_;
        const float* zp = (const float*)(F_WS + WS_ZSP) + (size_t)r * D + c0;
#pragma unroll
        for (int pc = 0; pc < 21; ++pc) if (pc < npcs) t[pc] = *(const f32x4*)(zp + (size_t)pc * 128 * D);
        xv = *(const f32x4*)((SUB == 0 ? F_IN(IN_XS) + (size_t)r * D : (const float*)(F_WS + WS_XS) + (size_t)r * D) + c0);
        gv = *(const f32x4*)(F_ADA + (size_t)(1 + (r >> 4)) * ADA_LD + goff + c0);
    }
    {
        const bf16* Zb = (const bf16*)(F_WS + ((SUB & 1) ? WS_ZB1 : WS_ZB0));
        v4u nx[4];
        if (gw < TP) {
#pragma unroll
            for (int j = 0; j < 4; ++j) nx[j] = *(const v4u*)(Zb + (size_t)gw * D + 8 * lane_ + 512 * j); }
        for (int row = gw; row < TP; row += NGW) {
            f32x4 v[8];
#pragma unroll
            for (int j = 0; j < 4; ++j) { const v4u w = nx[j];
                v[2 * j] = (f32x4){__uint_as_float(w.x << 16), __uint_as_float(w.x & 0xffff0000u), __uint_as_float(w.y << 16), __uint_as_float(w.y & 0xffff0000u)};
                v[2 * j + 1] = (f32x4){__uint_as_float(w.z << 16), __uint_as_float(w.z & 0xffff0000u), __uint_as_float(w.w << 16), __uint_as_float(w.w & 0xffff0000u)}; }
            if (row + NGW < TP) {
#pragma unroll
                for (int j = 0; j < 4; ++j) nx[j] = *(const v4u*)(Zb + (size_t)(row + NGW) * D + 8 * lane_ + 512 * j); }
            finish(row, 0, v, LAST ? F_OUT + O_YP + (size_t)row * D : nullptr, !LAST);
        }
    }
    for (int rr = F.vcu; rr < 256; rr += F.G) {
    for (int srep_ = 0; srep_ < LN_SREP; ++srep_) {
    asm volatile("" ::: "memory");
    __syncthreads();
    if (rr < 128) {
        LAS float* red = (LAS float*)F.lds;
        const int r = rr, row = TP + r, ci = 1 + (r >> 4), c0 = 256 * wave_ + 4 * lane_;
        const float* zp = (const float*)(F_WS + WS_ZSP) + (size_t)r * D + c0;
        float* xs = (float*)(F_WS + WS_XS) + (size_t)r * D;
        const float* ar = F_ADA + (size_t)ci * ADA_LD;
        if (!(LN_SPRE && rr == F.vcu && srep_ == 0)) {
#pragma unroll
            for (int pc = 0; pc < 21; ++pc) if (pc < npcs) t[pc] = *(const f32x4*)(zp + (size_t)pc * 128 * D);
            xv = *(const f32x4*)((SUB == 0 ? F_IN(IN_XS) + (size_t)r * D : (const float*)xs) + c0);
            gv = *(const f32x4*)(ar + goff + c0);
        }
        f32x4 v = t[0];
#pragma unroll
        for (int pc = 1; pc < 21; ++pc) if (pc < npcs) v += t[pc];
        v = xv * 1.41421356237309515f + (gv + 1.0f) * (v * gs);
        const float s = wave_sum((v.x + v.y) + (v.z + v.w));
        if (lane_ == 0) red[wave_] = s;
        __syncthreads();
        float tot = 0.f;
#pragma unroll
        for (int w = 0; w < 8; ++w) tot += red[w];
        const float mean = tot * (1.0f / D);
        v = v - mean;
        const float s2 = wave_sum((v.x * v.x + v.y * v.y) + (v.z * v.z + v.w * v.w));
        if (lane_ == 0) red[8 + wave_] = s2;
        __syncthreads();
        float tot2 = 0.f;
#pragma unroll
        for (int w = 0; w < 8; ++w) tot2 += red[8 + w];
        const float rstd = 1.0f / sqrtf(tot2 * (1.0f / D) + LN_EPS);
        v = v * rstd * *(const f32x4*)(g + c0) + *(const f32x4*)(b + c0);
        if (srep_ == LN_SREP - 1) *(f32x4*)((LAST ? F_OUT + O_YS + (size_t)r * D : xs) + c0) = v;
        if (H1) { const f32x4 h = v * (*(const f32x4*)(ar + osc1 + c0) + 1.0f) + *(const f32x4*)(ar + osh1 + c0); *(v2u*)(H1 + (size_t)row * D + c0) = (v2u){pk2(h.x, h.y), pk2(h.z, h.w)}; }
        if (H2o) { const f32x4 h = v * (*(const f32x4*)(ar + osc2 + c0) + 1.0f) + *(const f32x4*)(ar + osh2 + c0); *(v2u*)(H2o + (size_t)row * D + c0) = (v2u){pk2(h.x, h.y), pk2(h.z, h.w)}; }
    } else {
        const int row = MR + (rr - 128), c0 = 256 * wave_ + 4 * lane_;
        if (H1) *(v2u*)(H1 + (size_t)row * D + c0) = (v2u){0u, 0u};
        if (H2o) *(v2u*)(H2o + (size_t)row * D + c0) = (v2u){0u, 0u};
    }
    }
    }
}
__device__ __forceinline__ float logsigmoid_f(float x) { return fminf(x, 0.f) - __logf(1.0f + __expf(-fabsf(x))); }
__device__ __forceinline__ void gla_g2_phase(Frame& F, int u0, int u1, int ustart, int ustep) {
    const int tid_ = fresh_tid(), lane_ = tid_ & 63, wave_ = __builtin_amdgcn_readfirstlane(tid_ >> 6); (void)lane_; (void)wave_;
    constexpr int LDQ = 264;
    LAS bf16* QTs = (LAS bf16*)F.lds; LAS bf16* KTs = (LAS bf16*)(F.lds + 64 * LDQ * 2); LAS float* GL = (LAS float*)(F.lds + 2 * 64 * LDQ * 2);
    LAS float* BBs = (LAS float*)(F.lds + 2 * 64 * LDQ * 2 + 4096);
    LAS float* HS = (LAS float*)(F.lds + 2 * 64 * LDQ * 2 + 4096 + 65536);
    static_assert(2 * 64 * LDQ * 2 + 4096 + 65536 + 2048 <= LDSCTL_OFF, "G2 LDS");
    const bf16* Qg = (const bf16*)(F_WS + WS_QG); const bf16* Kg = (const bf16*)(F_WS + WS_KG); const float* GKL = (const float*)(F_WS + WS_GKL);
    bf16* QT = (bf16*)(F_WS + WS_QT); bf16* KDT = (bf16*)(F_WS + WS_KDT); bf16* P = (bf16*)(F_WS + WS_P); float* DEC = (float*)(F_WS + WS_DEC);
    const int fr = lane_ & 15, fq = lane_ >> 4;
    for (int unit = u0 + ustart; unit < u1; unit += ustep) {
        const int ch = unit >> 2, h = unit & 3;
        const int nrows = ch < 256 ? 64 : 16, row0 = ch < 256 ? ch * 64 : TP + (ch - 256) * 16;
#pragma unroll
        for (int i = 0; i < 4; ++i) { const int idx = tid_ + 512 * i, j = idx >> 5, seg = idx & 31; v4u qv = {0u, 0u, 0u, 0u}, kv = {0u, 0u, 0u, 0u};
            if (j < nrows) { qv = *(const v4u*)(Qg + (size_t)(row0 + j) * 1024 + h * 256 + seg * 8); kv = *(const v4u*)(Kg + (size_t)(row0 + j) * 1024 + h * 256 + seg * 8); }
            *(LAS v4u*)(QTs + j * LDQ + seg * 8) = qv; *(LAS v4u*)(KTs + j * LDQ + seg * 8) = kv; }
        if (tid_ < 256) { const int j = tid_ >> 2, q4 = tid_ & 3; f32x4 v = {0.f, 0.f, 0.f, 0.f}; if (j < nrows) v = *(const f32x4*)(GKL + (size_t)(row0 + j) * 16 + 4 * q4); *(LAS f32x4*)(GL + j * 16 + 4 * q4) = v; }
        __syncthreads();
        const int c = tid_ & 255, jh = tid_ >> 8, col = h * 256 + c, j0 = 32 * jh;
        {
            float w2[16];
#pragma unroll
            for (int r = 0; r < 16; ++r) w2[r] = F_IN(IN_WGK2)[r * 1024 + col];
            const float bias = F_IN(IN_BGK)[col];
            float sum = 0.f;
#pragma unroll 4
            for (int jj = 0; jj < 32; ++jj) { const int j = j0 + jj; float la = 0.f;
                if (j < nrows) { float x = bias;
#pragma unroll
                    for (int r4 = 0; r4 < 4; ++r4) { const f32x4 g = *(const LAS f32x4*)(GL + j * 16 + 4 * r4); x += g.x * w2[4 * r4] + g.y * w2[4 * r4 + 1] + g.z * w2[4 * r4 + 2] + g.w * w2[4 * r4 + 3]; }
                    la = logsigmoid_f(x) * 0.0625f; }
                BBs[j * 256 + c] = la; sum += la; }
            HS[jh * 256 + c] = sum;
        }
        __syncthreads();
        {
            const float h0 = HS[c], blast = h0 + HS[256 + c];
            float b = jh ? h0 : 0.f;
            bf16* qt_g = QT + ((size_t)unit * 64 + j0) * 256 + c;
            bf16* kd_g = KDT + ((size_t)unit * 256 + c) * 64 + j0;
            if (jh == 0) DEC[(size_t)unit * 256 + c] = __expf(blast);
#pragma unroll 1
            for (int j8 = 0; j8 < 4; ++j8) {
                float kd[8];
                if (j0 + j8 * 8 < nrows) {
#pragma unroll
                for (int e = 0; e < 8; ++e) { const int j = j0 + j8 * 8 + e;
                    b += BBs[j * 256 + c];
                    const float qv = bf2f(QTs[j * LDQ + c]), kv = bf2f(KTs[j * LDQ + c]);
                    const unsigned short qb = (unsigned short)f2bf(qv * __expf(b)), kb = (unsigned short)f2bf(kv * __expf(-b));
                    QTs[j * LDQ + c] = qb; KTs[j * LDQ + c] = kb; qt_g[(size_t)(j8 * 8 + e) * 256] = qb;
                    kd[e] = kv * __expf(blast - b); }
                } else {
#pragma unroll
                for (int e = 0; e < 8; ++e) { qt_g[(size_t)(j8 * 8 + e) * 256] = 0; kd[e] = 0.f; }
                }
                v4u o; o.x = pk2(kd[0], kd[1]); o.y = pk2(kd[2], kd[3]); o.z = pk2(kd[4], kd[5]); o.w = pk2(kd[6], kd[7]);
                *(v4u*)(kd_g + j8 * 8) = o;
            }
        }
        __syncthreads();
        {
            const int mi = wave_ & 3, nb = 2 * (wave_ >> 2);
            f32x4 acc0 = {0.f, 0.f, 0.f, 0.f}, acc1 = {0.f, 0.f, 0.f, 0.f};
#pragma unroll
            for (int s = 0; s < 8; ++s) {
                const bf16x8 a = *(const LAS bf16x8*)(QTs + (mi * 16 + fr) * LDQ + s * 32 + fq * 8);
                const bf16x8 b0 = *(const LAS bf16x8*)(KTs + (nb * 16 + fr) * LDQ + s * 32 + fq * 8);
                const bf16x8 b1 = *(const LAS bf16x8*)(KTs + (nb * 16 + 16 + fr) * LDQ + s * 32 + fq * 8);
                acc0 = MFMA16(b0, a, acc0); acc1 = MFMA16(b1, a, acc1);
            }
            const int i = mi * 16 + fr; bf16* pr = P + ((size_t)unit * 64 + i) * 64;
#pragma unroll
            for (int t = 0; t < 2; ++t) { const f32x4 a = t ? acc1 : acc0; const int jc = (nb + t) * 16 + 4 * fq;
                const float p0 = jc + 0 <= i ? a[0] : 0.f, p1 = jc + 1 <= i ? a[1] : 0.f, p2 = jc + 2 <= i ? a[2] : 0.f, p3 = jc + 3 <= i ? a[3] : 0.f;
                *(v2u*)(pr + jc) = (v2u){pk2(p0, p1), pk2(p2, p3)}; }
        }
        __syncthreads();
    }
}
constexpr size_t WS_SL = WS_UT, WS_GD = WS_SL + (size_t)16 * 4 * 256 * 512 * 4, WS_OB = WS_GD + (size_t)16 * 4 * 256 * 4;
static_assert(WS_OB + SZ_B16ACT <= WS_GLA_END && WS_GD % 256 == 0 && WS_OB % 256 == 0, "GLA recurrence workspace");
constexpr int GL_KDP = 144, GL_QTP = 528, GL_PP = 144;
constexpr int GL_KD = 0, GL_QT = GL_KD + 256 * GL_KDP, GL_P = GL_QT + 64 * GL_QTP, GL_DEC = GL_P + 64 * GL_PP, GL_END = GL_DEC + 1024;
static_assert(GL_END <= LDSCTL_OFF, "GLA LDS");
template <bool WITH_O>
__device__ __forceinline__ void gla_unit(Frame& F, f32x4 (&S)[16], int ch0, int nc, int h, int slice, int tok0, int tokstep, int nrows_o, int tid_, int wave_, int fr, int fq) {
    const bf16* VT = (const bf16*)(F_WS + WS_VTG); const bf16* KDT = (const bf16*)(F_WS + WS_KDT); const bf16* QT = (const bf16*)(F_WS + WS_QT); const bf16* P = (const bf16*)(F_WS + WS_P);
    const float* DEC = (const float*)(F_WS + WS_DEC); bf16* OB = (bf16*)(F_WS + WS_OB);
    LAS unsigned char* KDs = F.lds + GL_KD; LAS unsigned char* QTs = F.lds + GL_QT; LAS unsigned char* Ps = F.lds + GL_P; LAS float* DECs = (LAS float*)(F.lds + GL_DEC);
    const int vc = slice * 128 + wave_ * 16 + fr;
    const bf16* vtp = VT + (size_t)(h * 512 + vc) * MP + tok0 + 8 * fq;
    v4u rk[4], rq[4], rp; f32x4 rd;
#define GL_LOAD(ch) do { const size_t u_ = (size_t)(ch) * 4 + h; \
        _Pragma("unroll") for (int i_ = 0; i_ < 4; ++i_) { const int idx_ = tid_ + 512 * i_; rk[i_] = *(const v4u*)(KDT + (u_ * 256 + (idx_ >> 3)) * 64 + (idx_ & 7) * 8); } \
        if (WITH_O) { _Pragma("unroll") for (int i_ = 0; i_ < 4; ++i_) { const int idx_ = tid_ + 512 * i_; rq[i_] = *(const v4u*)(QT + (u_ * 64 + (idx_ >> 5)) * 256 + (idx_ & 31) * 8); } \
                      rp = *(const v4u*)(P + (u_ * 64 + (tid_ >> 3)) * 64 + (tid_ & 7) * 8); } \
        if (tid_ < 64) rd = *(const f32x4*)(DEC + u_ * 256 + 4 * tid_); } while (0)
#define GL_STORE() do { \
        _Pragma("unroll") for (int i_ = 0; i_ < 4; ++i_) { const int idx_ = tid_ + 512 * i_; *(LAS v4u*)(KDs + (idx_ >> 3) * GL_KDP + (idx_ & 7) * 16) = rk[i_]; } \
        if (WITH_O) { _Pragma("unroll") for (int i_ = 0; i_ < 4; ++i_) { const int idx_ = tid_ + 512 * i_; *(LAS v4u*)(QTs + (idx_ >> 5) * GL_QTP + (idx_ & 31) * 16) = rq[i_]; } \
                      *(LAS v4u*)(Ps + (tid_ >> 3) * GL_PP + (tid_ & 7) * 16) = rp; } \
        if (tid_ < 64) *(LAS f32x4*)(DECs + 4 * tid_) = rd; } while (0)
    GL_LOAD(ch0);
    for (int c = 0; c < nc; ++c) {
        GL_STORE();
        __syncthreads();
        if (c + 1 < nc) GL_LOAD(ch0 + c + 1);
        const bf16* vt = vtp + (size_t)c * tokstep;
        const bf16x8 vb0 = *(const bf16x8*)vt, vb1 = *(const bf16x8*)(vt + 32);
        if (WITH_O) {
            f32x4 o[4];
#pragma unroll
            for (int m2 = 0; m2 < 4; ++m2) o[m2] = (f32x4){0.f, 0.f, 0.f, 0.f};
#pragma unroll
            for (int ks = 0; ks < 8; ++ks) {
                const v4u sw = {pk2(S[2 * ks][0], S[2 * ks][1]), pk2(S[2 * ks][2], S[2 * ks][3]), pk2(S[2 * ks + 1][0], S[2 * ks + 1][1]), pk2(S[2 * ks + 1][2], S[2 * ks + 1][3])};
                const bf16x8 sb = __builtin_bit_cast(bf16x8, sw);
#pragma unroll
                for (int m2 = 0; m2 < 4; ++m2) {
                    LAS unsigned char* qp = QTs + (16 * m2 + fr) * GL_QTP + ks * 64 + fq * 8;
                    const v2u qlo = *(const LAS v2u*)qp, qhi = *(const LAS v2u*)(qp + 32);
                    const v4u qw = {qlo.x, qlo.y, qhi.x, qhi.y};
                    o[m2] = MFMA16(__builtin_bit_cast(bf16x8, qw), sb, o[m2]);
                }
                __builtin_amdgcn_sched_barrier(0);
            }
#pragma unroll
            for (int m2 = 0; m2 < 4; ++m2) {
                LAS unsigned char* pp = Ps + (16 * m2 + fr) * GL_PP + fq * 16;
                o[m2] = MFMA16(*(const LAS bf16x8*)pp, vb0, o[m2]);
                o[m2] = MFMA16(*(const LAS bf16x8*)(pp + 64), vb1, o[m2]);
            }
            bf16* obu = OB + ((size_t)tok0 + (size_t)c * tokstep) * D + h * 512;
            const unsigned olo = (unsigned)(4 * fq) * D + (unsigned)vc;
#pragma unroll
            for (int m2 = 0; m2 < 4; ++m2)
#pragma unroll
                for (int j = 0; j < 4; ++j) { const int i = 16 * m2 + 4 * fq + j; if (i < nrows_o) (obu + (size_t)(16 * m2 + j) * D)[olo] = (bf16)f2bf(o[m2][j]); }
        }
#pragma unroll
        for (int mi = 0; mi < 16; ++mi) {
            const f32x4 d4 = *(const LAS f32x4*)(DECs + 16 * mi + 4 * fq);
            LAS unsigned char* kp = KDs + (16 * mi + fr) * GL_KDP + fq * 16;
            const bf16x8 a0 = *(const LAS bf16x8*)kp, a1 = *(const LAS bf16x8*)(kp + 64);
            S[mi] = S[mi] * d4;
            S[mi] = MFMA16(a0, vb0, S[mi]);
            S[mi] = MFMA16(a1, vb1, S[mi]);
            if (mi & 1) __builtin_amdgcn_sched_barrier(0);
        }
        __syncthreads();
    }
#undef GL_LOAD
#undef GL_STORE
}
__device__ __forceinline__ void gla_pass1_phase(Frame& F) {
    const int tid_ = fresh_tid(), lane_ = tid_ & 63, wave_ = __builtin_amdgcn_readfirstlane(tid_ >> 6);
    const int fr = lane_ & 15, fq = lane_ >> 4;
    float* SL = (float*)(F_WS + WS_SL); float* GD = (float*)(F_WS + WS_GD); const float* DEC = (const float*)(F_WS + WS_DEC);
    for (int id = F.vcu; id < 15 * 16; id += F.G) {
        const int g = id >> 4, h = (id >> 2) & 3, slice = id & 3;
        f32x4 S[16];
#pragma unroll
        for (int mi = 0; mi < 16; ++mi) S[mi] = (f32x4){0.f, 0.f, 0.f, 0.f};
        gla_unit<false>(F, S, 16 * g, 16, h, slice, 16 * g * 64, 64, 0, tid_, wave_, fr, fq);
        const int vc = slice * 128 + wave_ * 16 + fr;
        float* slu = SL + (size_t)(g * 4 + h) * 256 * 512; const unsigned slo = (unsigned)(4 * fq) * 512 + (unsigned)vc;
#pragma unroll
        for (int mi = 0; mi < 16; ++mi)
#pragma unroll
            for (int j = 0; j < 4; ++j) (slu + (size_t)(16 * mi + j) * 512)[slo] = S[mi][j];
        if (slice == 0 && tid_ < 256) { float gd = 1.0f;
            for (int c = 0; c < 16; ++c) gd *= DEC[(size_t)((16 * g + c) * 4 + h) * 256 + tid_];
            GD[(size_t)(g * 4 + h) * 256 + tid_] = gd; }
    }
    if (G2_SPLIT && F.G > 240 && F.vcu >= 240) gla_g2_phase(F, 1024, NCH * 4, F.vcu - 240, F.G - 240);
}
__device__ __forceinline__ void gla_carry_phase(Frame& F) {
    const int tid_ = fresh_tid();
    float* SL = (float*)(F_WS + WS_SL); const float* GD = (const float*)(F_WS + WS_GD);
    for (int e = blockIdx.x * (NWAVES * 64) + tid_; e < 4 * 256 * 128; e += F.G * NWAVES * 64) {
        const int v4 = e & 127, k = (e >> 7) & 255, h = e >> 15;
        f32x4 S = {0.f, 0.f, 0.f, 0.f};
        f32x4 t[15]; float gd[15];
#pragma unroll
        for (int g = 0; g < 15; ++g) { t[g] = *(const f32x4*)(SL + ((size_t)(g * 4 + h) * 256 + k) * 512 + 4 * v4); gd[g] = GD[(size_t)(g * 4 + h) * 256 + k]; }
#pragma unroll
        for (int g = 0; g < 15; ++g) { *(f32x4*)(SL + ((size_t)(g * 4 + h) * 256 + k) * 512 + 4 * v4) = S; S = S * gd[g] + t[g]; }
        *(f32x4*)(SL + ((size_t)(15 * 4 + h) * 256 + k) * 512 + 4 * v4) = S;
    }
}
__device__ __forceinline__ void gla_pass2_phase(Frame& F, bool with_sample = true) {
    const int tid_ = fresh_tid(), lane_ = tid_ & 63, wave_ = __builtin_amdgcn_readfirstlane(tid_ >> 6);
    const int fr = lane_ & 15, fq = lane_ >> 4;
    const float* SL = (const float*)(F_WS + WS_SL);
    for (int id = F.vcu; with_sample && id < 128; id += F.G) {
        const int b = id >> 4, h = (id >> 2) & 3, slice = id & 3; const int vc = slice * 128 + wave_ * 16 + fr;
        const float* s0 = F_IN(IN_STATE) + ((size_t)(b * 4 + h) * 256) * 512; float* s1 = F_OUT + O_SS + ((size_t)(b * 4 + h) * 256) * 512;
        const unsigned slo = (unsigned)(4 * fq) * 512 + (unsigned)vc;
        f32x4 S[16];
#pragma unroll
        for (int mi = 0; mi < 16; ++mi)
#pragma unroll
            for (int j = 0; j < 4; ++j) S[mi][j] = (s0 + (size_t)(16 * mi + j) * 512)[slo];
        gla_unit<true>(F, S, 256 + b, 1, h, slice, TP + 16 * b, 64, 16, tid_, wave_, fr, fq);
#pragma unroll
        for (int mi = 0; mi < 16; ++mi)
#pragma unroll
            for (int j = 0; j < 4; ++j) (s1 + (size_t)(16 * mi + j) * 512)[slo] = S[mi][j];
    }
    for (int id = F.vcu; id < 256; id += F.G) {
        const int g = id >> 4, h = (id >> 2) & 3, slice = id & 3; const int vc = slice * 128 + wave_ * 16 + fr;
        const float* s0 = SL + ((size_t)(g * 4 + h) * 256) * 512; const unsigned slo = (unsigned)(4 * fq) * 512 + (unsigned)vc;
        f32x4 S[16];
#pragma unroll
        for (int mi = 0; mi < 16; ++mi)
#pragma unroll
            for (int j = 0; j < 4; ++j) S[mi][j] = (s0 + (size_t)(16 * mi + j) * 512)[slo];
        gla_unit<true>(F, S, 16 * g, 16, h, slice, 16 * g * 64, 64, 64, tid_, wave_, fr, fq);
        if (g == 15) { float* s1 = F_OUT + O_SP + ((size_t)h * 256) * 512;
#pragma unroll
            for (int mi = 0; mi < 16; ++mi)
#pragma unroll
                for (int j = 0; j < 4; ++j) (s1 + (size_t)(16 * mi + j) * 512)[slo] = S[mi][j]; }
    }
}
__device__ __forceinline__ void gla_gn_phase(Frame& F, bf16* OG) {
    const int tid_ = fresh_tid(), lane_ = tid_ & 63, wave_ = __builtin_amdgcn_readfirstlane(tid_ >> 6);
    const int gw = F.vcu * NWAVES + wave_, NGW = F.G * NWAVES;
    const bf16* OB = (const bf16*)(F_WS + WS_OB); const bf16* Gg = (const bf16*)(F_WS + WS_GG);
    const f32x4 gn0 = *(const f32x4*)(F_IN(IN_GNORM) + 8 * lane_), gn1 = *(const f32x4*)(F_IN(IN_GNORM) + 8 * lane_ + 4);
    v4u ovn = {0u, 0u, 0u, 0u}, gvn = {0u, 0u, 0u, 0u};
    if (gw < MR * 4) { const size_t off = (size_t)(gw >> 2) * D + (gw & 3) * 512 + 8 * lane_; ovn = *(const v4u*)(OB + off); gvn = *(const v4u*)(Gg + off); }
    for (int t = gw; t < MR * 4; t += NGW) {
        const int row = t >> 2, h = t & 3; const size_t off = (size_t)row * D + h * 512 + 8 * lane_;
        const v4u ov = ovn, gv = gvn;
        if (t + NGW < MR * 4) { const int t2 = t + NGW; const size_t off2 = (size_t)(t2 >> 2) * D + (t2 & 3) * 512 + 8 * lane_; ovn = *(const v4u*)(OB + off2); gvn = *(const v4u*)(Gg + off2); }
        float o[8], g[8];
#pragma unroll
        for (int i = 0; i < 4; ++i) { const unsigned ow = i == 0 ? ov.x : i == 1 ? ov.y : i == 2 ? ov.z : ov.w, gw2 = i == 0 ? gv.x : i == 1 ? gv.y : i == 2 ? gv.z : gv.w;
            o[2 * i] = bf2f((unsigned short)(ow & 0xffff)); o[2 * i + 1] = bf2f((unsigned short)(ow >> 16)); g[2 * i] = bf2f((unsigned short)(gw2 & 0xffff)); g[2 * i + 1] = bf2f((unsigned short)(gw2 >> 16)); }
        float ss = 0.f;
#pragma unroll
        for (int i = 0; i < 8; ++i) ss += o[i] * o[i];
        const float rinv = 1.0f / sqrtf(wave_sum(ss) * (1.0f / 512.0f) + RMS_EPS);
        float r[8];
#pragma unroll
        for (int i = 0; i < 8; ++i) r[i] = o[i] * rinv * (i < 4 ? gn0[i & 3] : gn1[i & 3]) * silu(g[i]);
        *(v4u*)(OG + off) = (v4u){pk2(r[0], r[1]), pk2(r[2], r[3]), pk2(r[4], r[5]), pk2(r[6], r[7])};
    }
}
struct AttnState { f32x4 o[8]; float m, l; };
template <class TabP, class VLoad>
__device__ __forceinline__ void attn_block(AttnState& st, const bf16x8 (&qf)[4], const bf16x8 (&kf)[2][4], TabP tab, int qpos, int kpos0, int nvalid_tiles, int fq, const VLoad& vload) {
    f32x4 s0 = {0.f, 0.f, 0.f, 0.f}, s1 = {0.f, 0.f, 0.f, 0.f};
#pragma unroll
    for (int s = 0; s < 4; ++s) { s0 = MFMA16(kf[0][s], qf[s], s0); s1 = MFMA16(kf[1][s], qf[s], s1); }
    const float scale = 0.08838834764831845f * 1.4426950408889634f;
    float sv[8]; float mx = -1e30f;
#pragma unroll
    for (int j = 0; j < 4; ++j) {
        int d0 = qpos - (kpos0 + 4 * fq + j); d0 = d0 < -256 ? -256 : (d0 > 256 ? 256 : d0);
        int d1 = qpos - (kpos0 + 16 + 4 * fq + j); d1 = d1 < -256 ? -256 : (d1 > 256 ? 256 : d1);
        sv[j] = s0[j] * scale + tab[d0 + 256];
        sv[4 + j] = nvalid_tiles > 1 ? s1[j] * scale + tab[d1 + 256] : -1e30f;
        mx = fmaxf(mx, fmaxf(sv[j], sv[4 + j]));
    }
    mx = rows_max(mx);
    const float mnew = fmaxf(st.m, mx), alpha = __builtin_amdgcn_exp2f(st.m - mnew);
    float p[8]; float rs = 0.f;
#pragma unroll
    for (int j = 0; j < 8; ++j) { p[j] = __builtin_amdgcn_exp2f(sv[j] - mnew); rs += p[j]; }
    st.l = st.l * alpha + rs;
    const bool grow = __builtin_amdgcn_ballot_w64(mnew > st.m) != 0ull;
    st.m = mnew;
    v4u pw; pw.x = pk2(p[0], p[1]); pw.y = pk2(p[2], p[3]); pw.z = pk2(p[4], p[5]); pw.w = pk2(p[6], p[7]);
    const bf16x8 pf = __builtin_bit_cast(bf16x8, pw);
#pragma unroll
    for (int dt = 0; dt < 8; ++dt) {
        const v2u lo = vload(dt, 0), hi = vload(dt, 1);
        const v4u vw = {lo.x, lo.y, hi.x, hi.y};
        if (grow) st.o[dt] = st.o[dt] * alpha;
        st.o[dt] = MFMA16(__builtin_bit_cast(bf16x8, vw), pf, st.o[dt]);
    }
}
__device__ __forceinline__ bf16x8 cvt8(const float* p) {
    const f32x4 a = *(const f32x4*)p, b = *(const f32x4*)(p + 4);
    const v4u w = {pk2(a.x, a.y), pk2(a.z, a.w), pk2(b.x, b.y), pk2(b.z, b.w)};
    return __builtin_bit_cast(bf16x8, w);
}
#ifndef AT_VPRE
#define AT_VPRE 2
#endif
#ifndef AT_RESCALE_ALWAYS
#define AT_RESCALE_ALWAYS 0
#endif
#ifndef AT_MODE2
#define AT_MODE2 1
#endif
#ifndef AT_SKEW
#define AT_SKEW 0
#endif
#ifndef AT_AHEAD2
#define AT_AHEAD2 0
#endif
#ifndef AT_BALANCE
#define AT_BALANCE 1
#endif
#ifndef AT_STAGGER
#define AT_STAGGER 0
#endif
constexpr int AT_KROW = 272, AT_VROW = 136;
constexpr int AT_KT = 0, AT_VT = 2 * 64 * AT_KROW, AT_TAB = AT_VT + (AT_SKEW ? 3 : 2) * 128 * AT_VROW, AT_END = AT_TAB + 16 * 516 * 4;
static_assert(AT_END <= LDSCTL_OFF, "attention LDS");
constexpr int AT_OS = 0, AT_ML = 65536;
template <int MODE>
__device__ __forceinline__ void attn_block64(AttnState& st, const bf16x8 (&qf)[4], const LAS unsigned char* kt, const LAS unsigned char* vt, const LAS float* tab, int qpos, int kpos0, int fr, int fq) {
    f32x4 sc[4];
#pragma unroll
    for (int t = 0; t < 4; ++t) { sc[t] = (f32x4){0.f, 0.f, 0.f, 0.f};
#pragma unroll
        for (int s = 0; s < 4; ++s) sc[t] = MFMA16(*(const LAS bf16x8*)(kt + (16 * t + fr) * AT_KROW + s * 64 + fq * 16), qf[s], sc[t]); }
    const LAS unsigned char* vp = vt + fr * AT_VROW + fq * 8;
    v2u vf[AT_VPRE ? AT_VPRE : 1][4];
#if AT_VPRE
#pragma unroll
    for (int dt = 0; dt < AT_VPRE; ++dt)
#pragma unroll
        for (int q = 0; q < 4; ++q) vf[dt][q] = *(const LAS v2u*)(vp + dt * 16 * AT_VROW + q * 32);
#endif
    const float scale = 0.08838834764831845f * 1.4426950408889634f;
    float sv[16]; float mx = -1e30f;
    const float ub = tab[512];
    const LAS float* tabn = tab + (qpos - kpos0 - 4 * fq + 256 - 63);
#pragma unroll
    for (int t = 0; t < 4; ++t)
#pragma unroll
        for (int j = 0; j < 4; ++j) {
            float bias = ub;
            if (MODE == 0) { int d0 = qpos - (kpos0 + 16 * t + 4 * fq + j); d0 = d0 < -256 ? -256 : (d0 > 256 ? 256 : d0); bias = tab[d0 + 256]; }
            if (MODE == 2) bias = tabn[63 - 16 * t - j];
            sv[4 * t + j] = sc[t][j] * scale + bias; mx = fmaxf(mx, sv[4 * t + j]); }
    mx = rows_max(mx);
    const float mnew = fmaxf(st.m, mx), alpha = __builtin_amdgcn_exp2f(st.m - mnew);
    float p[16]; float rs = 0.f;
#pragma unroll
    for (int j = 0; j < 16; ++j) { p[j] = __builtin_amdgcn_exp2f(sv[j] - mnew); rs += p[j]; }
    st.l = st.l * alpha + rs;
    const bool grow = __builtin_amdgcn_ballot_w64(mnew > st.m) != 0ull;
    st.m = mnew;
    const v4u pw0 = {pk2(p[0], p[1]), pk2(p[2], p[3]), pk2(p[4], p[5]), pk2(p[6], p[7])}, pw1 = {pk2(p[8], p[9]), pk2(p[10], p[11]), pk2(p[12], p[13]), pk2(p[14], p[15])};
    const bf16x8 pf0 = __builtin_bit_cast(bf16x8, pw0), pf1 = __builtin_bit_cast(bf16x8, pw1);
#if AT_RESCALE_ALWAYS
    (void)grow;
#pragma unroll
    for (int dt = 0; dt < 8; ++dt) st.o[dt] = st.o[dt] * alpha;
#else
    if (grow) {
        asm volatile("" ::: "memory");
#pragma unroll
        for (int dt = 0; dt < 8; ++dt) st.o[dt] = st.o[dt] * alpha;
    }
#endif
#pragma unroll
    for (int dt = 0; dt < 8; ++dt) {
#if AT_VPRE
        constexpr int NV_ = AT_VPRE; const int sl_ = dt % NV_;
        const v4u v0 = {vf[sl_][0].x, vf[sl_][0].y, vf[sl_][1].x, vf[sl_][1].y}, v1 = {vf[sl_][2].x, vf[sl_][2].y, vf[sl_][3].x, vf[sl_][3].y};
        st.o[dt] = MFMA16(__builtin_bit_cast(bf16x8, v0), pf0, st.o[dt]);
        st.o[dt] = MFMA16(__builtin_bit_cast(bf16x8, v1), pf1, st.o[dt]);
        if (dt + NV_ < 8) {
#pragma unroll
            for (int q = 0; q < 4; ++q) vf[sl_][q] = *(const LAS v2u*)(vp + (dt + NV_) * 16 * AT_VROW + q * 32);
        }
#else
        const LAS unsigned char* vq = vp + dt * 16 * AT_VROW;
        const v2u a0 = *(const LAS v2u*)vq, a1 = *(const LAS v2u*)(vq + 32), b0 = *(const LAS v2u*)(vq + 64), b1 = *(const LAS v2u*)(vq + 96);
        const v4u v0 = {a0.x, a0.y, a1.x, a1.y}, v1 = {b0.x, b0.y, b1.x, b1.y};
        st.o[dt] = MFMA16(__builtin_bit_cast(bf16x8, v0), pf0, st.o[dt]);
        st.o[dt] = MFMA16(__builtin_bit_cast(bf16x8, v1), pf1, st.o[dt]);
#endif
    }
}
struct AttnP { bf16x8 pf0, pf1; float alpha; bool grow; };
template <bool UNIB>
__device__ __forceinline__ void attn_qks(AttnState& st, AttnP& P, const bf16x8 (&qf)[4], const LAS unsigned char* kt, const LAS float* tab, int qpos, int kpos0, int fr, int fq) {
    f32x4 sc[4];
#pragma unroll
    for (int t = 0; t < 4; ++t) { sc[t] = (f32x4){0.f, 0.f, 0.f, 0.f};
#pragma unroll
        for (int s = 0; s < 4; ++s) sc[t] = MFMA16(*(const LAS bf16x8*)(kt + (16 * t + fr) * AT_KROW + s * 64 + fq * 16), qf[s], sc[t]); }
    const float scale = 0.08838834764831845f * 1.4426950408889634f;
    float sv[16]; float mx = -1e30f;
    const float ub = tab[512];
#pragma unroll
    for (int t = 0; t < 4; ++t)
#pragma unroll
        for (int j = 0; j < 4; ++j) {
            float bias = ub;
            if (!UNIB) { int d0 = qpos - (kpos0 + 16 * t + 4 * fq + j); d0 = d0 < -256 ? -256 : (d0 > 256 ? 256 : d0); bias = tab[d0 + 256]; }
            sv[4 * t + j] = sc[t][j] * scale + bias; mx = fmaxf(mx, sv[4 * t + j]); }
    mx = rows_max(mx);
    const float mnew = fmaxf(st.m, mx), alpha = __builtin_amdgcn_exp2f(st.m - mnew);
    float p[16]; float rs = 0.f;
#pragma unroll
    for (int j = 0; j < 16; ++j) { p[j] = __builtin_amdgcn_exp2f(sv[j] - mnew); rs += p[j]; }
    st.l = st.l * alpha + rs;
    P.grow = __builtin_amdgcn_ballot_w64(mnew > st.m) != 0ull; P.alpha = alpha;
    st.m = mnew;
    const v4u pw0 = {pk2(p[0], p[1]), pk2(p[2], p[3]), pk2(p[4], p[5]), pk2(p[6], p[7])}, pw1 = {pk2(p[8], p[9]), pk2(p[10], p[11]), pk2(p[12], p[13]), pk2(p[14], p[15])};
    P.pf0 = __builtin_bit_cast(bf16x8, pw0); P.pf1 = __builtin_bit_cast(bf16x8, pw1);
}
__device__ __forceinline__ void attn_pv(AttnState& st, const AttnP& P, const LAS unsigned char* vt, int fr, int fq) {
    if (P.grow) {
        asm volatile("" ::: "memory");
#pragma unroll
        for (int dt = 0; dt < 8; ++dt) st.o[dt] = st.o[dt] * P.alpha;
    }
#pragma unroll
    for (int dt = 0; dt < 8; ++dt) {
        const LAS unsigned char* vp = vt + (dt * 16 + fr) * AT_VROW + fq * 8;
        const v2u a0 = *(const LAS v2u*)vp, a1 = *(const LAS v2u*)(vp + 32), b0 = *(const LAS v2u*)(vp + 64), b1 = *(const LAS v2u*)(vp + 96);
        const v4u v0 = {a0.x, a0.y, a1.x, a1.y}, v1 = {b0.x, b0.y, b1.x, b1.y};
        st.o[dt] = MFMA16(__builtin_bit_cast(bf16x8, v0), P.pf0, st.o[dt]);
        st.o[dt] = MFMA16(__builtin_bit_cast(bf16x8, v1), P.pf1, st.o[dt]);
    }
}
#ifndef AT_PINGPONG
#define AT_PINGPONG 0
#endif
template <bool COMPUTE = true, int ABL = 0>
__device__ __forceinline__ void attn_phase(Frame& F, const bf16* Qb, bf16* Ob) {
    const int tid_ = fresh_tid(), lane_ = tid_ & 63, wave_ = __builtin_amdgcn_readfirstlane(tid_ >> 6); (void)lane_; (void)wave_;
    const bf16* Kb = (const bf16*)(F_WS + WS_KB); const bf16* VTb = (const bf16*)(F_WS + WS_VTB); const bf16* VTC = (const bf16*)(F_WS + WS_VTC);
    const int fr = lane_ & 15, fq = lane_ >> 4;
    for (int sidx = F.vcu; COMPUTE && !(ABL & 4) && sidx < 128; sidx += F.G) {
        const int b = sidx >> 4, h = sidx & 15; const size_t qrow = (size_t)TP + b * 16 + fr;
        LAS float* tab = (LAS float*)(F.lds + AT_ML + 1024);
        for (int i = tid_; i < 513; i += NWAVES * 64) tab[i] = F_IN(IN_REL)[h * 513 + i] * 1.4426950408889634f;
        __syncthreads();
        AttnState st;
#pragma unroll
        for (int dt = 0; dt < 8; ++dt) st.o[dt] = (f32x4){0.f, 0.f, 0.f, 0.f};
        st.m = -1e30f; st.l = 0.f;
        bf16x8 qf[4];
#pragma unroll
        for (int s = 0; s < 4; ++s) {
            const float* qp = (const float*)(F_WS + WS_ZSP) + (size_t)(b * 16 + fr) * D + h * 128 + s * 32 + fq * 8;
            f32x4 q0 = *(const f32x4*)qp, q1 = *(const f32x4*)(qp + 4);
#pragma unroll
            for (int pc = 1; pc < 8; ++pc) { q0 += *(const f32x4*)(qp + (size_t)pc * 128 * D); q1 += *(const f32x4*)(qp + (size_t)pc * 128 * D + 4); }
            const v4u qw = {pk2(q0.x, q0.y), pk2(q0.z, q0.w), pk2(q1.x, q1.y), pk2(q1.z, q1.w)};
            qf[s] = __builtin_bit_cast(bf16x8, qw); }
        const float* ck = F_IN(IN_CK) + (size_t)b * 512 * D + h * 128;
        for (int blk = wave_; blk < 17; blk += NWAVES) {
            if (blk < 16) {
                const int kb = blk * 32;
                bf16x8 kf[2][4];
#pragma unroll
                for (int t = 0; t < 2; ++t)
#pragma unroll
                    for (int s = 0; s < 4; ++s) kf[t][s] = cvt8(ck + (size_t)(kb + 16 * t + fr) * D + s * 32 + fq * 8);
                const bf16* vb = VTC + ((size_t)b * 2048 + h * 128 + fr) * 512 + kb + 4 * fq;
                v2u vr[8][2];
#pragma unroll
                for (int dt = 0; dt < 8; ++dt) { vr[dt][0] = *(const v2u*)(vb + (size_t)dt * 16 * 512); vr[dt][1] = *(const v2u*)(vb + (size_t)dt * 16 * 512 + 16); }
                attn_block(st, qf, kf, tab, 512 + fr, kb, 2, fq, [&](int dt, int half) { return vr[dt][half]; });
            } else {
                bf16x8 kf[2][4];
#pragma unroll
                for (int s = 0; s < 4; ++s) { kf[0][s] = *(const bf16x8*)(Kb + ((size_t)TP + b * 16 + fr) * D + h * 128 + s * 32 + fq * 8); kf[1][s] = kf[0][s]; }
                const bf16* vb = VTb + (size_t)(h * 128 + fr) * MP + TP + b * 16 + 4 * fq;
                attn_block(st, qf, kf, tab, 512 + fr, 512, 1, fq, [&](int dt, int half) { return *(const v2u*)(vb + (size_t)dt * 16 * MP + half * 16); });
            }
        }
        float l = rows_sum(st.l);
        LAS f32x4* OS = (LAS f32x4*)(F.lds + AT_OS); LAS f32x2v* ML = (LAS f32x2v*)(F.lds + AT_ML);
#pragma unroll
        for (int dt = 0; dt < 8; ++dt) OS[(wave_ * 8 + dt) * 64 + lane_] = st.o[dt];
        if (fq == 0) ML[wave_ * 16 + fr] = (f32x2v){st.m, l};
        __syncthreads();
        {
            float M = -1e30f; f32x2v ml[8];
#pragma unroll
            for (int w = 0; w < 8; ++w) { ml[w] = ML[w * 16 + fr]; M = fmaxf(M, ml[w].x); }
            float L = 0.f; f32x4 o = {0.f, 0.f, 0.f, 0.f};
#pragma unroll
            for (int w = 0; w < 8; ++w) { const float e = __builtin_amdgcn_exp2f(ml[w].x - M); L += ml[w].y * e; o += OS[(w * 8 + wave_) * 64 + lane_] * e; }
            o = o * (1.0f / L);
            *(v2u*)(Ob + qrow * D + h * 128 + wave_ * 16 + 4 * fq) = (v2u){pk2(o[0], o[1]), pk2(o[2], o[3])};
        }
        __syncthreads();
    }
    LAS unsigned char* Kt = F.lds + AT_KT; LAS unsigned char* Vt = F.lds + AT_VT; LAS float* TbAll = (LAS float*)(F.lds + AT_TAB);
    const int k_key = tid_ >> 4, k_seg = tid_ & 15, v_d = tid_ >> 2, v_seg = tid_ & 3;
    __syncthreads();
    for (int i = tid_; i < 16 * 513; i += NWAVES * 64) { const int hh = i / 513, e = i - hh * 513; TbAll[hh * 516 + e] = F_IN(IN_REL)[i] * 1.4426950408889634f; }
#define AT_LOAD(R, KG, VG, blk) do { R[0] = *(const v4u*)((KG) + (size_t)(blk) * 64 * D); R[1] = *(const v4u*)((KG) + (size_t)((blk) * 64 + 32) * D); R[2] = *(const v4u*)((VG) + (blk) * 64); R[3] = *(const v4u*)((VG) + (blk) * 64 + 32); } while (0)
#define AT_STORE2(R, kbuf, vbuf) do { LAS unsigned char* kd_ = Kt + (kbuf) * (64 * AT_KROW) + k_key * AT_KROW + k_seg * 16; *(LAS v4u*)kd_ = R[0]; *(LAS v4u*)(kd_ + 32 * AT_KROW) = R[1]; \
            LAS unsigned char* vd_ = Vt + (vbuf) * (128 * AT_VROW) + v_d * AT_VROW + v_seg * 16; *(LAS v2u*)vd_ = (v2u){R[2].x, R[2].y}; *(LAS v2u*)(vd_ + 8) = (v2u){R[2].z, R[2].w}; \
            *(LAS v2u*)(vd_ + 64) = (v2u){R[3].x, R[3].y}; *(LAS v2u*)(vd_ + 72) = (v2u){R[3].z, R[3].w}; } while (0)
#define AT_STORE(R, buf) AT_STORE2(R, buf, buf)
#define AT_TASK(ID, H_, QT_, QROW_, KBLO_, NBLK_, WLO_, WHI_, KG_, VG_) do { H_ = (ID) >> 7; const int cp_ = (ID) & 127, n0_ = 2 * cp_, n_ = n0_ + (wave_ >> 2); QT_ = 8 * cp_ + wave_; QROW_ = (size_t)QT_ * 16 + fr; \
            KBLO_ = (n0_ > 8 ? n0_ - 8 : 0) * 64; NBLK_ = ((n0_ + 2) * 64 - KBLO_) >> 6; WLO_ = (n_ > 8 ? n_ - 8 : 0) * 64; WHI_ = (n_ + 1) * 64; \
            KG_ = Kb + (size_t)(KBLO_ + k_key) * D + H_ * 128 + k_seg * 8; VG_ = VTb + (size_t)(H_ * 128 + v_d) * MP + KBLO_ + v_seg * 8; } while (0)
    const bool bal_ = AT_BALANCE && F.G == 256;
#define AT_TASKID(k) (bal_ ? ((k) < 7 ? F.vcu + 256 * (k) : (F.vcu >= 128 && (k) < 9 ? 1792 + 128 * ((k) - 7) + (F.vcu - 128) : 2048)) : F.vcu + F.G * (k))
    int id = F.vcu, kq_ = 0;
    if (id < 2048 && !(ABL & 8)) {
        int h, qt, kb_lo, nblk, wlo, whi; size_t qrow; const bf16* kg; const bf16* vg;
        AT_TASK(id, h, qt, qrow, kb_lo, nblk, wlo, whi, kg, vg);
        v4u r0[4]; bf16x8 qf[4];
#if AT_AHEAD2
        v4u r1[4];
        AT_LOAD(r0, kg, vg, 0); AT_LOAD(r1, kg, vg, 1);
#else
        AT_LOAD(r0, kg, vg, 0);
#endif
#pragma unroll
        for (int s = 0; s < 4; ++s) qf[s] = *(const bf16x8*)(Qb + qrow * D + h * 128 + s * 32 + fq * 8);
        AT_STORE(r0, 0);
        __syncthreads();
        int vs_ = 0, vprev_ = 0; (void)vs_; (void)vprev_;
        for (;;) {
            const int nid = AT_TASKID(kq_ + 1); const bool has_next = nid < 2048;
            int hN = 0, qtN = 0, kb_loN = 0, nblkN = 0, wloN = 0, whiN = 0; size_t qrowN = 0; const bf16* kgN = kg; const bf16* vgN = vg;
            if (has_next) AT_TASK(nid, hN, qtN, qrowN, kb_loN, nblkN, wloN, whiN, kgN, vgN);
            bf16x8 qn[4];
#pragma unroll
            for (int s = 0; s < 4; ++s) qn[s] = qf[s];
            const LAS float* Tb = TbAll + h * 516;
            AttnState st;
#pragma unroll
            for (int dt = 0; dt < 8; ++dt) st.o[dt] = (f32x4){0.f, 0.f, 0.f, 0.f};
            st.m = -1e30f; st.l = 0.f;
#if AT_SKEW
#define AT_QKS(kb_, kt_) do { if ((kb_) + 63 + 256 <= 16 * qt) attn_qks<true>(st, PP, qf, kt_, Tb, (int)qrow, kb_, fr, fq); else attn_qks<false>(st, PP, qf, kt_, Tb, (int)qrow, kb_, fr, fq); } while (0)
#define AT_STEP(bi, RL, RW) do { const int kb_ = kb_lo + 64 * (bi), cur_ = (bi) & 1; \
            if (!(ABL & 1)) { if ((bi) + 1 < nblk) AT_LOAD(r0, kg, vg, (bi) + 1); else if (has_next) AT_LOAD(r0, kgN, vgN, 0); } \
            if ((bi) + 1 == nblk && has_next) { _Pragma("unroll") for (int s = 0; s < 4; ++s) qn[s] = *(const bf16x8*)(Qb + qrowN * D + hN * 128 + s * 32 + fq * 8); } \
            const LAS unsigned char* kt = Kt + cur_ * (64 * AT_KROW); const LAS unsigned char* vt = Vt + vs_ * (128 * AT_VROW); \
            const bool act_ = kb_ >= wlo && kb_ < whi; \
            if (lo_) { if (act_) { \
                if (kb_ + 63 + 256 <= 16 * qt) attn_block64<1>(st, qf, kt, vt, Tb, (int)qrow, kb_, fr, fq); \
                else if (AT_MODE2 && 16 * qt + 15 - kb_ <= 256) attn_block64<2>(st, qf, kt, vt, Tb, (int)qrow, kb_, fr, fq); \
                else attn_block64<0>(st, qf, kt, vt, Tb, (int)qrow, kb_, fr, fq); } } \
            else { if (pend_) attn_pv(st, PP, Vt + vprev_ * (128 * AT_VROW), fr, fq); pend_ = false; if (act_) { AT_QKS(kb_, kt); pend_ = true; } } \
            const int vn_ = vs_ == 2 ? 0 : vs_ + 1; \
            if (!(ABL & 1)) { if ((bi) + 1 < nblk || has_next) AT_STORE2(r0, cur_ ^ 1, vn_); } \
            vprev_ = vs_; vs_ = vn_; \
            __syncthreads(); } while (0)
            AttnP PP; bool pend_ = false; const bool lo_ = wave_ < 4;
            for (int bi = 0; bi < nblk; bi += 2) { AT_STEP(bi, r0, r0); AT_STEP(bi + 1, r0, r0); }
            if (pend_) attn_pv(st, PP, Vt + vprev_ * (128 * AT_VROW), fr, fq);
#undef AT_QKS
#elif AT_PINGPONG
#define AT_QKS(kb_, kt_) do { if ((kb_) + 63 + 256 <= 16 * qt) attn_qks<true>(st, PP, qf, kt_, Tb, (int)qrow, kb_, fr, fq); else attn_qks<false>(st, PP, qf, kt_, Tb, (int)qrow, kb_, fr, fq); } while (0)
#define AT_STEP(bi, RL, RW) do { const int kb_ = kb_lo + 64 * (bi), cur_ = (bi) & 1; \
            if ((bi) + 2 < nblk) AT_LOAD(RL, kg, vg, (bi) + 2); else if (has_next) AT_LOAD(RL, kgN, vgN, (bi) + 2 - nblk); \
            if ((bi) + 1 == nblk && has_next) { _Pragma("unroll") for (int s = 0; s < 4; ++s) qn[s] = *(const bf16x8*)(Qb + qrowN * D + hN * 128 + s * 32 + fq * 8); } \
            const LAS unsigned char* kt = Kt + cur_ * (64 * AT_KROW); const LAS unsigned char* vt = Vt + cur_ * (128 * AT_VROW); const LAS unsigned char* vtp = Vt + (cur_ ^ 1) * (128 * AT_VROW); \
            const bool act_ = kb_ >= wlo && kb_ < whi; \
            if (lo_) { if (act_) AT_QKS(kb_, kt); } else { if (pend_) attn_pv(st, PP, vtp, fr, fq); pend_ = false; } \
            __syncthreads(); \
            if (lo_) { if (act_) attn_pv(st, PP, vt, fr, fq); } else { if (act_) { AT_QKS(kb_, kt); pend_ = true; } } \
            if ((bi) + 1 < nblk || has_next) AT_STORE(RW, cur_ ^ 1); \
            __syncthreads(); } while (0)
            AttnP PP; bool pend_ = false; const bool lo_ = wave_ < 4;
            for (int bi = 0; bi < nblk; bi += 2) { AT_STEP(bi, r0, r1); AT_STEP(bi + 1, r1, r0); }
            if (pend_) attn_pv(st, PP, Vt + 1 * (128 * AT_VROW), fr, fq);
#undef AT_QKS
#elif AT_AHEAD2
#define AT_STEP(bi, RL, RW) do { const int kb_ = kb_lo + 64 * (bi), cur_ = (bi) & 1; \
            if ((bi) + 2 < nblk) AT_LOAD(RL, kg, vg, (bi) + 2); else if (has_next) AT_LOAD(RL, kgN, vgN, (bi) + 2 - nblk); \
            if ((bi) + 1 == nblk && has_next) { _Pragma("unroll") for (int s = 0; s < 4; ++s) qn[s] = *(const bf16x8*)(Qb + qrowN * D + hN * 128 + s * 32 + fq * 8); } \
            if (COMPUTE && kb_ >= wlo && kb_ < whi) { \
                const LAS unsigned char* kt = Kt + cur_ * (64 * AT_KROW); const LAS unsigned char* vt = Vt + cur_ * (128 * AT_VROW); \
                if (kb_ + 63 + 256 <= 16 * qt) attn_block64<1>(st, qf, kt, vt, Tb, (int)qrow, kb_, fr, fq); \
                else if (AT_MODE2 && 16 * qt + 15 - kb_ <= 256) attn_block64<2>(st, qf, kt, vt, Tb, (int)qrow, kb_, fr, fq); \
                else attn_block64<0>(st, qf, kt, vt, Tb, (int)qrow, kb_, fr, fq); } \
            if ((bi) + 1 < nblk || has_next) AT_STORE(RW, cur_ ^ 1); \
            __syncthreads(); } while (0)
            for (int bi = 0; bi < nblk; bi += 2) { AT_STEP(bi, r0, r1); AT_STEP(bi + 1, r1, r0); }
#else
#define AT_STEP(bi, RL, RW) do { const int kb_ = kb_lo + 64 * (bi), cur_ = (bi) & 1; \
            if (!(ABL & 1)) { if ((bi) + 1 < nblk) AT_LOAD(r0, kg, vg, (bi) + 1); else if (has_next) AT_LOAD(r0, kgN, vgN, 0); } \
            if ((bi) + 1 == nblk && has_next) { _Pragma("unroll") for (int s = 0; s < 4; ++s) qn[s] = *(const bf16x8*)(Qb + qrowN * D + hN * 128 + s * 32 + fq * 8); } \
            if (COMPUTE && kb_ >= wlo && kb_ < whi) { \
                const LAS unsigned char* kt = Kt + cur_ * (64 * AT_KROW); const LAS unsigned char* vt = Vt + cur_ * (128 * AT_VROW); \
                if (kb_ + 63 + 256 <= 16 * qt) attn_block64<1>(st, qf, kt, vt, Tb, (int)qrow, kb_, fr, fq); \
                else if (AT_MODE2 && 16 * qt + 15 - kb_ <= 256) attn_block64<2>(st, qf, kt, vt, Tb, (int)qrow, kb_, fr, fq); \
                else attn_block64<0>(st, qf, kt, vt, Tb, (int)qrow, kb_, fr, fq); } \
            if (!(ABL & 1)) { if ((bi) + 1 < nblk || has_next) AT_STORE(r0, cur_ ^ 1); } \
            __syncthreads(); } while (0)
            for (int bi = 0; bi < nblk; bi += 2) { AT_STEP(bi, r0, r0); AT_STEP(bi + 1, r0, r0); }
#endif
#undef AT_STEP
            if (COMPUTE && (ABL & 2)) { float l = rows_sum(st.l); float acc_ = l;
#pragma unroll
                for (int dt = 0; dt < 8; ++dt) acc_ += st.o[dt][0] + st.o[dt][1] + st.o[dt][2] + st.o[dt][3];
                if (acc_ == 1.2345e-30f) Ob[0] = 0; }
            if (COMPUTE && !(ABL & 2)) {
                float l = rows_sum(st.l);
                const float inv = 1.0f / l;
#pragma unroll
                for (int dt = 0; dt < 8; ++dt) { const f32x4 o = st.o[dt] * inv;
                    *(v2u*)(Ob + qrow * D + h * 128 + dt * 16 + 4 * fq) = (v2u){pk2(o[0], o[1]), pk2(o[2], o[3])}; }
            }
            if (!has_next) break;
            id = nid; ++kq_; h = hN; qt = qtN; qrow = qrowN; kb_lo = kb_loN; nblk = nblkN; wlo = wloN; whi = whiN; kg = kgN; vg = vgN;
#pragma unroll
            for (int s = 0; s < 4; ++s) qf[s] = qn[s];
        }
    }
#undef AT_LOAD
#undef AT_STORE
#undef AT_STORE2
#undef AT_TASK
#undef AT_TASKID
}
#ifndef PHDUP
#define PHDUP 0
#endif
#ifndef PHSEL
#define PHSEL 0x7fffffff
#endif
#ifndef G2_SPLIT
#define G2_SPLIT 1
#endif
#ifndef PHDUP_N
#define PHDUP_N 1
#endif
#ifndef PHDUP_NOEPI
#define PHDUP_NOEPI 0
#endif
#define PHASE(bit, ...) do { if constexpr ((PHSEL >> (bit)) & 1) { __VA_ARGS__; } if constexpr ((PHDUP >> (bit)) & 1) { for (int d_ = 0; d_ < PHDUP_N; ++d_) { __syncthreads(); dup_skip_ = PHDUP_NOEPI != 0; __VA_ARGS__; dup_skip_ = false; } } } while (0)
#define GEMM2(ORD, ...) do { typedef __VA_ARGS__ Ops_; ORD S_; S_.G = F.G; S_.c = (int)blockIdx.x; Ops_ E_{F.a, F.G}; pg8::gemm_phase2<Ops_, ORD>(F.lds, S_, E_, dup_skip_); } while (0)
typedef pg8::SegOrder<65, 43, 0, 0, 0, 0, 0, 0, 32> OrdUp;
typedef pg8::SegOrder<64, 8, 0, 0, 0, 0, 21, 8, 86> OrdDown;
typedef pg8::SegOrder<64, 8, 0, 0, 0, 0, 8, 8, 32> OrdOut;
typedef pg8::SegOrder<65, 17, 8, 65, 0, 0, 0, 0, 32> OrdAin;
typedef pg8::SegOrder<65, 8, 8, 65, 65, 43, 0, 0, 32> OrdKVUp;
typedef pg8::SegOrder<64, 8, 0, 0, 0, 0, 8, 8, 32> OrdQ;

__global__ void __launch_bounds__(NWAVES * 64, 2) trunk_fwd(Args args) {
    extern __shared__ __attribute__((aligned(16))) unsigned char lds[];
    Frame F; bool dup_skip_ = false; (void)dup_skip_;
    F.lds = (LAS unsigned char*)lds;
    F.G = gridDim.x; { const int bx = blockIdx.x; F.vcu = (F.G % 8 == 0) ? (bx % 8) * (F.G / 8) + bx / 8 : bx; }
    F.a = (ArgsP)__builtin_amdgcn_kernarg_segment_ptr(); (void)args;
#define WSP (F.a->ws)
    volatile LAS unsigned* MISC = (volatile LAS unsigned*)(F.lds + MISC_OFF);
    for (int u = threadIdx.x; u < (LDS_BYTES - LDSCTL_OFF) / 4; u += NWAVES * 64) ((LAS unsigned*)(F.lds + LDSCTL_OFF))[u] = 0u;
    __syncthreads();
    XcdBarrier bar = xcd_barrier_post((unsigned*)(WSP + WS_CTL) + CW_BAR, MISC + 8);
#ifdef PROBE_BAR2
#define GRID_BAR() do { xcd_barrier(bar); xcd_barrier(bar); } while (0)
#else
#define GRID_BAR() xcd_barrier(bar)
#endif
#define H ((bf16*)(WSP + WS_H))
#define H2 ((bf16*)(WSP + WS_H2))
#define XA ((float*)(WSP + WS_XA))
#define Z ((float*)(WSP + WS_Z))
#define lng (F_IN(IN_LNG))
#define lnb (F_IN(IN_LNB))

    PHASE(1, p0_ada(F));
    __syncthreads();
    PHASE(0, p0_convert(F));
    GRID_BAR();
    PHASE(2, mod0_phase(F));
    GRID_BAR();
    PHASE(3, GEMM2(OrdUp, pg8::OpsUp<WS_WUP + 0 * SZ_WUP, 0, 0, 0>));
    GRID_BAR();
    PHASE(4, GEMM2(OrdDown, pg8::OpsRes<WS_HID, WS_WDN + 0 * SZ_WDN, FF, 0, ada_off(0, 0, 2), 1>));
    GRID_BAR();
    PHASE(5, ln_phase<0>(F, ada_off(0, 1, 0), ada_off(0, 1, 1), H, -1, -1, nullptr, ada_off(0, 0, 2), 0.5f, 21));
    GRID_BAR();
    PHASE(6, GEMM2(OrdAin, pg8::OpsAin));
    GRID_BAR();
    PHASE(8, gla_g2_phase(F, 0, G2_SPLIT && F.G > 240 ? 1024 : NCH * 4, F.vcu, F.G));
    GRID_BAR();
    PHASE(9, gla_pass1_phase(F));
    GRID_BAR();
    PHASE(15, gla_carry_phase(F));
    GRID_BAR();
    PHASE(11, gla_pass2_phase(F, !dup_skip_));
    GRID_BAR();
    PHASE(10, gla_gn_phase(F, H));
    GRID_BAR();
    PHASE(7, GEMM2(OrdOut, pg8::OpsRes<WS_H, WS_WAO, D, 1, ada_off(0, 1, 2), 0>));
    GRID_BAR();
    PHASE(5, ln_phase<1>(F, ada_off(0, 2, 0), ada_off(0, 2, 1), H, -1, -1, nullptr, ada_off(0, 1, 2), 1.0f, 8));
    GRID_BAR();
    PHASE(3, GEMM2(OrdUp, pg8::OpsUp<WS_WUP + 1 * SZ_WUP, 0, 0, 0>));
    GRID_BAR();
    PHASE(4, GEMM2(OrdDown, pg8::OpsRes<WS_HID, WS_WDN + 1 * SZ_WDN, FF, 2, ada_off(0, 2, 2), 1>));
    GRID_BAR();
    PHASE(5, ln_phase<2>(F, ada_off(1, 0, 0), ada_off(1, 0, 1), H, ADA_KV_SHIFT, ADA_KV_SCALE, H2, ada_off(0, 2, 2), 0.5f, 21));
    GRID_BAR();
    PHASE(12, GEMM2(OrdKVUp, pg8::OpsKVUp<WS_WUP + 2 * SZ_WUP, 0, 0, 0>));
    GRID_BAR();
    PHASE(4, GEMM2(OrdDown, pg8::OpsRes<WS_HID, WS_WDN + 2 * SZ_WDN, FF, 3, ada_off(1, 0, 2), 1>));
    GRID_BAR();
    PHASE(5, ln_phase<3>(F, ada_off(1, 1, 0), ada_off(1, 1, 1), H, -1, -1, nullptr, ada_off(1, 0, 2), 0.5f, 21));
    GRID_BAR();
    PHASE(13, GEMM2(OrdQ, pg8::OpsQ));
    GRID_BAR();
#ifndef ATT_REP
#define ATT_REP 1
#endif
    #ifdef ATT_SKEL
#ifndef ATT_SKEL_ABL
#define ATT_SKEL_ABL 0
#define ATT_SKEL_COMPUTE false
#endif
    attn_phase<true>(F, H2, H);
    for (int rep_ = 1; rep_ < ATT_REP; ++rep_) { __syncthreads(); attn_phase<ATT_SKEL_COMPUTE, ATT_SKEL_ABL>(F, H2, H); }
#else
    for (int rep_ = 0; rep_ < ATT_REP; ++rep_) { if (rep_) __syncthreads(); attn_phase<true>(F, H2, H); }
#endif
    GRID_BAR();
    PHASE(7, GEMM2(OrdOut, pg8::OpsRes<WS_H, WS_WBO, D, 4, ada_off(1, 1, 2), 0>));
    GRID_BAR();
    PHASE(5, ln_phase<4>(F, ada_off(1, 2, 0), ada_off(1, 2, 1), H, -1, -1, nullptr, ada_off(1, 1, 2), 1.0f, 8));
    GRID_BAR();
    PHASE(3, GEMM2(OrdUp, pg8::OpsUp<WS_WUP + 3 * SZ_WUP, 0, 0, 0>));
    GRID_BAR();
    PHASE(4, GEMM2(OrdDown, pg8::OpsRes<WS_HID, WS_WDN + 3 * SZ_WDN, FF, 5, ada_off(1, 2, 2), 1>));
    GRID_BAR();
    PHASE(5, ln_phase<5>(F, -1, -1, nullptr, -1, -1, nullptr, ada_off(1, 2, 2), 0.5f, 21));
#undef WSP
#undef H
#undef H2
#undef XA
#undef Z
#undef lng
#undef lnb
}

extern "C" void kernel_launch(void* const* d_in, const int* in_sizes, int n_in, void* d_out, int out_size, void* d_ws, size_t ws_size, hipStream_t stream) {
    static int grid = 0;
    if (grid == 0) {
        if (n_in != 24 || ws_size < WS_END) { fprintf(stderr, "kernel_launch: unexpected problem (n_in %d, ws %zu, need %zu)\n", n_in, ws_size, (size_t)WS_END); grid = -1; return; }
        int dev = 0, cus = 0, per_cu = 0;
        if (hipGetDevice(&dev) != hipSuccess || hipDeviceGetAttribute(&cus, hipDeviceAttributeMultiprocessorCount, dev) != hipSuccess) { grid = -1; return; }
        if (hipFuncSetAttribute((const void*)trunk_fwd, hipFuncAttributeMaxDynamicSharedMemorySize, LDS_BYTES) != hipSuccess) { fprintf(stderr, "kernel_launch: hipFuncSetAttribute failed\n"); grid = -1; return; }
        if (hipOccupancyMaxActiveBlocksPerMultiprocessor(&per_cu, (const void*)trunk_fwd, NWAVES * 64, LDS_BYTES) != hipSuccess || per_cu < 1) { fprintf(stderr, "kernel_launch: occupancy query says %d blocks per CU\n", per_cu); }
        (void)hipGetLastError();
        grid = cus;
    }
    if (grid < 0) return;
    (void)in_sizes; (void)out_size;
    if (hipMemsetAsync((char*)d_ws + WS_CTL, 0, CTL_ZERO_BYTES, stream) != hipSuccess) return;
    Args a{};
    for (int i = 0; i < 24; ++i) a.in[i] = (const float*)d_in[i];
    a.out = (float*)d_out; a.ws = (unsigned char*)d_ws;
    hipLaunchKernelGGL(trunk_fwd, dim3(grid), dim3(NWAVES * 64), LDS_BYTES, stream, a);
}
```

Before: 5.903 ms.

## Store GEMM weights in K-tiled blocked layout for contiguous B-tile loads

The weight conversion pass now writes the transposed bf16 weights into a tiled layout of 256-row by 64-column blocks. The GEMM mainloop computes B addresses with tile-aware strides whenever the operand is a tiled weight, so each staged B tile is one contiguous region. This aims to reduce address strides and improve DRAM and TLB locality on weight loads, at the cost of per-unit branching on the B stride. It also lowers ADA_DBN from 16 to 8 and adds optional, default-off variants for blocked V^T storage and pieces-first scheduling.

```diff
diff --git a/kernel.hip b/kernel.hip
--- a/kernel.hip
+++ b/kernel.hip
@@ -6,6 +6,15 @@
 #endif
 #ifndef PG8_WGM
 #define PG8_WGM 4
+#endif
+#ifndef W_TILED
+#define W_TILED 1
+#endif
+#ifndef VT_BLOCKED
+#define VT_BLOCKED 0
+#endif
+#ifndef PG8_PIECES_FIRST
+#define PG8_PIECES_FIRST 0
 #endif
 #ifndef PG8_SP2
 #define PG8_SP2 true
@@ -202,9 +211,16 @@
     __device__ __forceinline__ bool next(int i, UnitX& u) const {
         int L = i * G + c; if (L >= TOT) return false;
         int g = 0, nM = NM0, nN = NN0; bool piece = false;
+#if PG8_PIECES_FIRST
+        if (CP > 0 && L < CP) { g = 3; piece = true; nM = 1; nN = 1; }
+        else { L -= CP;
+            if (L >= C0) { L -= C0; g = 1; nM = NM1; nN = NN1;
+                if (L >= C1) { L -= C1; g = 2; nM = NM2; nN = NN2; } } }
+#else
         if (L >= C0) { L -= C0; g = 1; nM = NM1; nN = NN1;
             if (L >= C1) { L -= C1; g = 2; nM = NM2; nN = NN2;
                 if (L >= C2) { L -= C2; g = 3; piece = true; nM = 1; nN = 1; } } }
+#endif
         constexpr int PNN = PCS_NN > 0 ? PCS_NN : 1;
         const int pc = L / PNN, ppn = L - pc * PNN;
         const int nwg = nM * nN;
@@ -286,6 +302,21 @@
             }
         }
 }
+__device__ __forceinline__ void epi_vtblk(const f32x4 (&acc)[2][2][4][2], const UnitX& u, int wr, int wc, int fr, int fq, bf16_t* O) {
+    const int row0 = u.pm * BM + wr * 64 + fr, col0 = u.pn * BM + wc * 32 + 8 * fq;
+#pragma unroll
+    for (int ai = 0; ai < 2; ++ai)
+#pragma unroll
+        for (int m = 0; m < 4; ++m) {
+            const int row = row0 + ai * HALF + m * 16;
+#pragma unroll
+            for (int bj = 0; bj < 2; ++bj) {
+                const f32x4 v0 = acc[ai][bj][m][0], v1 = acc[ai][bj][m][1]; const int col = col0 + bj * HALF;
+                u32x4 w; w.x = cvt_pk_bf16(v0[0], v0[1]); w.y = cvt_pk_bf16(v0[2], v0[3]); w.z = cvt_pk_bf16(v1[0], v1[1]); w.w = cvt_pk_bf16(v1[2], v1[3]);
+                st16_wt(O + ((size_t)(col >> 6) * 2048 + row) * 64 + (col & 63), w);
+            }
+        }
+}
 __device__ __forceinline__ void epi_kout(const f32x4 (&acc)[2][2][4][2], const UnitX& u, int wr, int wc, int fr, int fq, float* fp, int fdelta) {
     if (u.pm < 62) return;
     const int row0 = u.pm * BM + wr * 64 + fr, col0 = u.pn * BM + wc * 32 + 8 * fq;
@@ -322,13 +353,16 @@
     __device__ __forceinline__ void gap(int ui, bool last, int tid) const { if (CVHI > CVLO) { OPS_AP; cv_gap(ap, CVLO, CVHI, ui, CVPER, last, (int)blockIdx.x * 8 + (tid >> 6), G * 8, tid & 63); } }
     __device__ __forceinline__ const char* abase(int) const { return (const char*)(a->ws + WS_H); }
     __device__ __forceinline__ const char* bbase(int) const { return (const char*)(a->ws + WOFF); }
-    __device__ __forceinline__ void operator()(const f32x4 (&acc)[2][2][4][2], const UnitX& u, int wr, int wc, int fr, int fq) const { OPS_AP; epi_up(acc, u, wr, wc, fr, fq, (bf16_t*)(ap->ws + WS_HID)); }
+    __device__ __forceinline__ bool btiled(int) const { return W_TILED != 0; }
+    __device__ __forceinline__ void operator()(const f32x4 (&acc)[2][2][4][2], const UnitX& u, int wr, int wc, int fr, int fq) const { OPS_AP; epi_up(
+acc, u, wr, wc, fr, fq, (bf16_t*)(ap->ws + WS_HID)); }
 };
 template <size_t AOFF, size_t WOFF, int KR, int SUB, int GOFF, int SHALF> struct OpsRes {
     static constexpr int KROW = KR; ArgsP a; int G;
     __device__ __forceinline__ void gap(int, bool, int) const {}
     __device__ __forceinline__ const char* abase(int) const { return (const char*)(a->ws + AOFF); }
     __device__ __forceinline__ const char* bbase(int) const { return (const char*)(a->ws + WOFF); }
+    __device__ __forceinline__ bool btiled(int) const { return W_TILED != 0; }
     __device__ __forceinline__ void operator()(const f32x4 (&acc)[2][2][4][2], const UnitX& u, int wr, int wc, int fr, int fq) const { OPS_AP;
         if (u.g == 0) {
             const void* xsrc = SUB == 0 ? (const void*)ap->in[0] : (const void*)(ap->ws + (((SUB - 1) & 1) ? WS_ZB1 : WS_ZB0));
@@ -342,8 +376,13 @@
     __device__ __forceinline__ void gap(int, bool, int) const {}
     __device__ __forceinline__ const char* abase(int g) const { return (const char*)(a->ws + (g == 0 ? WS_H : WS_WAV)); }
     __device__ __forceinline__ const char* bbase(int g) const { return (const char*)(a->ws + (g == 0 ? WS_WAN : WS_H)); }
+    __device__ __forceinline__ bool btiled(int g) const { return W_TILED != 0 && g == 0; }
     __device__ __forceinline__ void operator()(const f32x4 (&acc)[2][2][4][2], const UnitX& u, int wr, int wc, int fr, int fq) const { OPS_AP;
+#if VT_BLOCKED
+        if (u.g == 1) { epi_vtblk(acc, u, wr, wc, fr, fq, (bf16_t*)(ap->ws + WS_VTG)); return; }
+#else
         if (u.g == 1) { epi_b16(acc, u, wr, wc, fr, fq, (bf16_t*)(ap->ws + WS_VTG), E_MP, u.pn * BM, 1.0f); return; }
+#endif
         const int pn = u.pn;
         if (pn < 4) epi_b16(acc, u, wr, wc, fr, fq, (bf16_t*)(ap->ws + WS_QG), 1024, pn * BM, 0.0625f);
         else if (pn < 8) epi_b16(acc, u, wr, wc, fr, fq, (bf16_t*)(ap->ws + WS_KG), 1024, (pn - 4) * BM, 1.0f);
@@ -360,6 +399,7 @@
     __device__ __forceinline__ void gap(int ui, bool last, int tid) const { if (CVHI > CVLO) { OPS_AP; cv_gap(ap, CVLO, CVHI, ui, CVPER, last, (int)blockIdx.x * 8 + (tid >> 6), G * 8, tid & 63); } }
     __device__ __forceinline__ const char* abase(int g) const { return (const char*)(a->ws + (g == 0 ? WS_H2 : (g == 1 ? WS_WV : WS_H))); }
     __device__ __forceinline__ const char* bbase(int g) const { return (const char*)(a->ws + (g == 0 ? WS_WK : (g == 1 ? WS_H2 : WUPOFF))); }
+    __device__ __forceinline__ bool btiled(int g) const { return W_TILED != 0 && g != 1; }
     __device__ __forceinline__ void operator()(const f32x4 (&acc)[2][2][4][2], const UnitX& u, int wr, int wc, int fr, int fq) const { OPS_AP;
         if (u.g == 2) epi_up(acc, u, wr, wc, fr, fq, (bf16_t*)(ap->ws + WS_HID));
         else if (u.g == 0) { epi_b16(acc, u, wr, wc, fr, fq, (bf16_t*)(ap->ws + WS_KB), E_D, u.pn * BM, 1.0f); epi_kout(acc, u, wr, wc, fr, fq, ap->out + O_KP, (int)(O_KS - O_KP)); }
@@ -370,6 +410,7 @@
     __device__ __forceinline__ void gap(int, bool, int) const {}
     __device__ __forceinline__ const char* abase(int) const { return (const char*)(a->ws + WS_H); }
     __device__ __forceinline__ const char* bbase(int) const { return (const char*)(a->ws + WS_WQ); }
+    __device__ __forceinline__ bool btiled(int) const { return W_TILED != 0; }
     __device__ __forceinline__ void operator()(const f32x4 (&acc)[2][2][4][2], const UnitX& u, int wr, int wc, int fr, int fq) const { OPS_AP;
         if (u.g == 0) epi_b16(acc, u, wr, wc, fr, fq, (bf16_t*)(ap->ws + WS_H2), E_D, u.pn * BM, 1.0f);
         else epi_part(acc, u, wr, wc, fr, fq, (float*)(ap->ws + WS_ZSP)); }
@@ -379,13 +420,16 @@
     constexpr bool ALIGN_EPI = PG8_ALIGN_EPI, SP2 = PG8_SP2;
     const int tid = fresh_tid(), wid = __builtin_amdgcn_readfirstlane(tid >> 6), lane = tid & 63, wr = wid >> 2, wc = wid & 3, fr = lane & 15, fq = lane >> 4;
     constexpr int K = Ops::KROW;
-    unsigned voffA[2], voffB[2];
+    unsigned voffA[2], voffB[2], voffBt[2];
 #pragma unroll
     for (int i = 0; i < 2; ++i) { int R, C; stage_rc(tid * 16 + i * 8192, R, C); const int Rb = (R & ~31) + perm32(R & 31);
-        voffA[i] = (unsigned)(R * K + C) * 2u; voffB[i] = (unsigned)(Rb * K + C) * 2u; }
+        voffA[i] = (unsigned)(R * K + C) * 2u; voffB[i] = (unsigned)(Rb * K + C) * 2u; voffBt[i] = (unsigned)(Rb * BK + C) * 2u; }
     const size_t kstep = (size_t)(BK * 2);
     const size_t hstep = (size_t)HALF * K * 2;
     const size_t tstep = 2 * hstep;
+    constexpr size_t kstepT = (size_t)256 * BK * 2, hstepT = (size_t)HALF * BK * 2, tstepT = (size_t)(K / BK) * kstepT;
+#define PG8_BT(g_) (E.btiled(g_))
+#define PG8_BADDR(u_) (E.bbase((u_).g) + (size_t)(u_).pn * (PG8_BT((u_).g) ? tstepT : tstep) + (size_t)(u_).kt0 * (PG8_BT((u_).g) ? kstepT : kstep))
     const unsigned ldsw = (unsigned)wid * 1024u;
     const int aoff = lds_byte(wr * 64 + fr, fq * 8), boff = lds_byte(wc * 32 + fr, fq * 8);
 #define PG8_SA(b, h) (((b) * 2 + (h)) * HTB)
@@ -412,54 +456,57 @@
 #pragma unroll
                 for (int n = 0; n < 2; ++n) acc[a][b][m][n] = (f32x4){0.f, 0.f, 0.f, 0.f};
     bf16x8 At[4][2], B0[2][2], B1[2][2];
-    const char* cA = E.abase(cur.g) + (size_t)cur.pm * tstep + (size_t)cur.kt0 * kstep; const char* cB = E.bbase(cur.g) + (size_t)cur.pn * tstep + (size_t)cur.kt0 * kstep;
+    const char* cA = E.abase(cur.g) + (size_t)cur.pm * tstep + (size_t)cur.kt0 * kstep; const char* cB = PG8_BADDR(cur);
+    { const bool bt0_ = PG8_BT(cur.g); const size_t hB = bt0_ ? hstepT : hstep, kB = bt0_ ? kstepT : kstep; unsigned vB[2] = {bt0_ ? voffBt[0] : voffB[0], bt0_ ? voffBt[1] : voffB[1]};
     if constexpr (SP2) {
-        PG8_STAGE(PG8_SB(0, 0), cB, voffB); PG8_STAGE(PG8_SB(0, 1), cB + hstep, voffB); PG8_STAGE(PG8_SA(0, 0), cA, voffA); PG8_STAGE(PG8_SA(0, 1), cA + hstep, voffA);
+        PG8_STAGE(PG8_SB(0, 0), cB, vB); PG8_STAGE(PG8_SB(0, 1), cB + hB, vB); PG8_STAGE(PG8_SA(0, 0), cA, voffA); PG8_STAGE(PG8_SA(0, 1), cA + hstep, voffA);
         if (wr == 1) PG8_BAR;
         PG8_WAIT_V(2); PG8_BAR;
-        PG8_STAGE(PG8_SB(1, 0), cB + kstep, voffB); PG8_STAGE(PG8_SA(1, 0), cA + kstep, voffA); PG8_STAGE(PG8_SB(1, 1), cB + hstep + kstep, voffB);
+        PG8_STAGE(PG8_SB(1, 0), cB + kB, vB); PG8_STAGE(PG8_SA(1, 0), cA + kstep, voffA); PG8_STAGE(PG8_SB(1, 1), cB + hB + kB, vB);
         PG8_WAIT_V(6); PG8_BAR;
     } else {
-        PG8_STAGE(PG8_SB(0, 0), cB, voffB); PG8_STAGE(PG8_SA(0, 0), cA, voffA); PG8_STAGE(PG8_SB(0, 1), cB + hstep, voffB); PG8_STAGE(PG8_SA(0, 1), cA + hstep, voffA);
+        PG8_STAGE(PG8_SB(0, 0), cB, vB); PG8_STAGE(PG8_SA(0, 0), cA, voffA); PG8_STAGE(PG8_SB(0, 1), cB + hB, vB); PG8_STAGE(PG8_SA(0, 1), cA + hstep, voffA);
         if (wr == 1) PG8_BAR;
         PG8_WAIT_V(4); PG8_BAR;
-        PG8_STAGE(PG8_SB(1, 0), cB + kstep, voffB); PG8_STAGE(PG8_SA(1, 0), cA + kstep, voffA); PG8_STAGE(PG8_SB(1, 1), cB + hstep + kstep, voffB);
+        PG8_STAGE(PG8_SB(1, 0), cB + kB, vB); PG8_STAGE(PG8_SA(1, 0), cA + kstep, voffA); PG8_STAGE(PG8_SB(1, 1), cB + hB + kB, vB);
         PG8_WAIT_V(6); PG8_BAR;
-    }
+    } }
     for (;;) {
         const bool has_next = S.next(ui + 1, nxt);
-        const char* nA = cA; const char* nB = cB; if (has_next) { nA = E.abase(nxt.g) + (size_t)nxt.pm * tstep + (size_t)nxt.kt0 * kstep; nB = E.bbase(nxt.g) + (size_t)nxt.pn * tstep + (size_t)nxt.kt0 * kstep; }
+        const char* nA = cA; const char* nB = cB; if (has_next) { nA = E.abase(nxt.g) + (size_t)nxt.pm * tstep + (size_t)nxt.kt0 * kstep; nB = PG8_BADDR(nxt); }
+        const bool btc = PG8_BT(cur.g), btn = has_next ? PG8_BT(nxt.g) : btc;
         const int nt = cur.nkt;
         for (int t = 0; t < nt; t += 2) {
             const bool last = (t == nt - 2);
             const char* a1 = cA + (size_t)(t + 1) * kstep;
-            const char* a2 = last ? nA : cA + (size_t)(t + 2) * kstep; const char* b2 = last ? nB : cB + (size_t)(t + 2) * kstep;
-            const char* a3 = a2 + kstep; const char* b3 = b2 + kstep;
+            const bool bto = last ? btn : btc; const size_t hB = bto ? hstepT : hstep, kB = bto ? kstepT : kstep; unsigned vB[2] = {bto ? voffBt[0] : voffB[0], bto ? voffBt[1] : voffB[1]};
+            const char* a2 = last ? nA : cA + (size_t)(t + 2) * kstep; const char* b2 = last ? nB : cB + (size_t)(t + 2) * kB;
+            const char* a3 = a2 + kstep; const char* b3 = b2 + kB;
             if constexpr (SP2) {
             PG8_LDB(B0, 0, 0); PG8_LDB(B1, 0, 1); PG8_SCHED; PG8_LDA(At, 0, 0); PG8_STAGE(PG8_SA(1, 1), a1 + hstep, voffA);
             PG8_WAIT_V(8); PG8_WAIT_L(0); PG8_BAR; PG8_MMA(0, 0, At, B0); PG8_MMA(0, 1, At, B1); PG8_BAR; PG8_SCHED;
-            PG8_LDA(At, 0, 1); PG8_STAGE(PG8_SB(0, 0), b2, voffB); PG8_STAGE(PG8_SB(0, 1), b2 + hstep, voffB); PG8_STAGE(PG8_SA(0, 0), a2, voffA);
+            PG8_LDA(At, 0, 1); PG8_STAGE(PG8_SB(0, 0), b2, vB); PG8_STAGE(PG8_SB(0, 1), b2 + hB, vB); PG8_STAGE(PG8_SA(0, 0), a2, voffA);
             PG8_WAIT_V(8); PG8_WAIT_L(0); PG8_BAR; PG8_MMA(1, 0, At, B0); PG8_MMA(1, 1, At, B1); PG8_BAR; PG8_SCHED;
             PG8_LDB(B0, 1, 0); PG8_LDB(B1, 1, 1); PG8_SCHED; PG8_LDA(At, 1, 0); PG8_STAGE(PG8_SA(0, 1), a2 + hstep, voffA);
             PG8_WAIT_V(8); PG8_WAIT_L(0); PG8_BAR; PG8_MMA(0, 0, At, B0); PG8_MMA(0, 1, At, B1); PG8_BAR; PG8_SCHED;
-            PG8_LDA(At, 1, 1); PG8_STAGE(PG8_SB(1, 0), b3, voffB); PG8_STAGE(PG8_SB(1, 1), b3 + hstep, voffB); PG8_STAGE(PG8_SA(1, 0), a3, voffA);
+            PG8_LDA(At, 1, 1); PG8_STAGE(PG8_SB(1, 0), b3, vB); PG8_STAGE(PG8_SB(1, 1), b3 + hB, vB); PG8_STAGE(PG8_SA(1, 0), a3, voffA);
             PG8_WAIT_V(8); PG8_WAIT_L(0); PG8_BAR; PG8_MMA(1, 0, At, B0); PG8_MMA(1, 1, At, B1); PG8_BAR; PG8_SCHED;
             } else {
             PG8_LDB(B0, 0, 0); PG8_SCHED; PG8_LDA(At, 0, 0); PG8_STAGE(PG8_SA(1, 1), a1 + hstep, voffA);
             PG8_WAIT_L(8); PG8_BAR; PG8_WAIT_L(0); PG8_MMA(0, 0, At, B0); PG8_BAR; PG8_SCHED;
-            PG8_LDB(B1, 0, 1); PG8_STAGE(PG8_SB(0, 0), b2, voffB);
+            PG8_LDB(B1, 0, 1); PG8_STAGE(PG8_SB(0, 0), b2, vB);
             PG8_BAR; PG8_WAIT_L(0); PG8_MMA(0, 1, At, B1); PG8_BAR;
             PG8_LDA(At, 0, 1); PG8_STAGE(PG8_SA(0, 0), a2, voffA);
             PG8_BAR; PG8_WAIT_L(0); PG8_MMA(1, 0, At, B0); PG8_BAR; PG8_SCHED;
-            PG8_STAGE(PG8_SB(0, 1), b2 + hstep, voffB);
+            PG8_STAGE(PG8_SB(0, 1), b2 + hB, vB);
             PG8_WAIT_V(6); PG8_BAR; PG8_MMA(1, 1, At, B1); PG8_BAR;
             PG8_LDB(B0, 1, 0); PG8_SCHED; PG8_LDA(At, 1, 0); PG8_STAGE(PG8_SA(0, 1), a2 + hstep, voffA);
             PG8_WAIT_L(8); PG8_BAR; PG8_WAIT_L(0); PG8_MMA(0, 0, At, B0); PG8_BAR; PG8_SCHED;
-            PG8_LDB(B1, 1, 1); PG8_STAGE(PG8_SB(1, 0), b3, voffB);
+            PG8_LDB(B1, 1, 1); PG8_STAGE(PG8_SB(1, 0), b3, vB);
             PG8_BAR; PG8_WAIT_L(0); PG8_MMA(0, 1, At, B1); PG8_BAR;
             PG8_LDA(At, 1, 1); PG8_STAGE(PG8_SA(1, 0), a3, voffA);
             PG8_BAR; PG8_WAIT_L(0); PG8_MMA(1, 0, At, B0); PG8_BAR; PG8_SCHED;
-            PG8_STAGE(PG8_SB(1, 1), b3 + hstep, voffB);
+            PG8_STAGE(PG8_SB(1, 1), b3 + hB, vB);
             PG8_WAIT_V(6); PG8_BAR; PG8_MMA(1, 1, At, B1); PG8_BAR;
             }
         }
@@ -483,6 +530,8 @@
     PG8_WAIT_V(0);
     if constexpr (!ALIGN_EPI) { if (wr == 0) PG8_BAR; }
     PG8_BAR;
+#undef PG8_BT
+#undef PG8_BADDR
 #undef PG8_SA
 #undef PG8_SB
 #undef PG8_STAGE
@@ -562,8 +611,11 @@
     }
     __syncthreads();
 }
+#ifndef CV_TILED_KPAIR
+#define CV_TILED_KPAIR 1
+#endif
 #ifndef ADA_DBN
-#define ADA_DBN 16
+#define ADA_DBN 8
 #endif
 #ifndef CV_KPAIR
 #define CV_KPAIR 1
@@ -620,7 +672,7 @@
 #define IN_REL 22
 #define IN_WBO 23
 
-struct TrItem { const float* W; bf16* WT; int ldw, ldt, kind, coff, k0, n0; };
+struct TrItem { const float* W; bf16* WT; int ldw, ldt, kind, coff, k0, n0, tiled; };
 __device__ __forceinline__ void tr_load(const TrItem& t, float (&v)[32], int lane) {
     const int nn = lane & 31; const int col = tr_nmap(t.kind, t.n0 + nn, t.coff);
 #pragma unroll
@@ -635,7 +687,9 @@
 #pragma unroll
     for (int j = 0; j < 4; ++j) { const int n = (lane >> 3) + 8 * j; const LAS float* s = scr + (8 * c) * 33 + n;
         v4u o; o.x = pk2(s[0 * 33], s[1 * 33]); o.y = pk2(s[2 * 33], s[3 * 33]); o.z = pk2(s[4 * 33], s[5 * 33]); o.w = pk2(s[6 * 33], s[7 * 33]);
-        st16_wt(t.WT + (size_t)(t.n0 + n) * t.ldt + t.k0 + 8 * c, o); }
+        const int nr_ = t.n0 + n;
+        bf16* dst_ = t.tiled ? t.WT + ((((size_t)(nr_ >> 8) * (t.ldt >> 6) + (t.k0 >> 6)) * 256 + (nr_ & 255)) << 6) + 8 * c : t.WT + (size_t)nr_ * t.ldt + t.k0 + 8 * c;
+        st16_wt(dst_, o); }
     LDS_WAIT(); asm volatile("" ::: "memory");
 }
 __device__ __forceinline__ void p0_convert(Frame& F) {
@@ -645,20 +699,27 @@
     constexpr int I_UP = 32 * 344, I_DN = 86 * 64, I_AN = 32 * 136, I_SQ = 32 * 64, I_CV = 8 * 64;
     constexpr int NITEMS = 4 * I_UP + 4 * I_DN + I_AN + 6 * I_SQ + 8 * I_CV;
     auto decode = [&](int it, TrItem& t) {
-        unsigned char* ws = F_WS; int r = it; int nblk; t.kind = 0; t.coff = 0;
+        unsigned char* ws = F_WS; int r = it; int nblk; t.kind = 0; t.coff = 0; t.tiled = W_TILED;
         if (r < 4 * I_UP) { const int m = r / I_UP; r -= m * I_UP; t.W = F_IN(IN_WUP) + (size_t)m * D * FF2; t.ldw = FF2; t.ldt = D; nblk = 344; t.kind = 1; t.WT = (bf16*)(ws + WS_WUP + (size_t)m * SZ_WUP); }
         else if ((r -= 4 * I_UP) < 4 * I_DN) { const int m = r / I_DN; r -= m * I_DN; t.W = F_IN(IN_WDN) + (size_t)m * FF * D; t.ldw = D; t.ldt = FF; nblk = 64; t.kind = 2; t.WT = (bf16*)(ws + WS_WDN + (size_t)m * SZ_WDN); }
         else if ((r -= 4 * I_DN) < I_AN) { t.W = F_IN(IN_WAIN); t.ldw = 6160; t.ldt = D; nblk = 136; t.kind = 3; t.WT = (bf16*)(ws + WS_WAN); }
-        else if ((r -= I_AN) < I_SQ) { t.W = F_IN(IN_WAIN); t.ldw = 6160; t.ldt = D; nblk = 64; t.coff = 2048; t.WT = (bf16*)(ws + WS_WAV); }
+        else if ((r -= I_AN) < I_SQ) { t.W = F_IN(IN_WAIN); t.ldw = 6160; t.ldt = D; nblk = 64; t.coff = 2048; t.WT = (bf16*)(ws + WS_WAV); t.tiled = 0; }
         else if ((r -= I_SQ) < I_SQ) { t.W = F_IN(IN_WAOUT); t.ldw = D; t.ldt = D; nblk = 64; t.WT = (bf16*)(ws + WS_WAO); }
         else if ((r -= I_SQ) < I_SQ) { t.W = F_IN(IN_WKV); t.ldw = 2 * D; t.ldt = D; nblk = 64; t.WT = (bf16*)(ws + WS_WK); }
-        else if ((r -= I_SQ) < I_SQ) { t.W = F_IN(IN_WKV); t.ldw = 2 * D; t.ldt = D; nblk = 64; t.coff = D; t.WT = (bf16*)(ws + WS_WV); }
+        else if ((r -= I_SQ) < I_SQ) { t.W = F_IN(IN_WKV); t.ldw = 2 * D; t.ldt = D; nblk = 64; t.coff = D; t.WT = (bf16*)(ws + WS_WV); t.tiled = 0; }
         else if ((r -= I_SQ) < I_SQ) { t.W = F_IN(IN_WBQ); t.ldw = D; t.ldt = D; nblk = 64; t.WT = (bf16*)(ws + WS_WQ); }
         else if ((r -= I_SQ) < I_SQ) { t.W = F_IN(IN_WBO); t.ldw = D; t.ldt = D; nblk = 64; t.WT = (bf16*)(ws + WS_WBO); }
-        else { r -= I_SQ; const int b = r / I_CV; r -= b * I_CV; t.W = F_IN(IN_CV) + (size_t)b * 512 * D; t.ldw = D; t.ldt = 512; nblk = 64; t.WT = (bf16*)(ws + WS_VTC + (size_t)b * 2048 * 512 * 2); }
+        else { r -= I_SQ; const int b = r / I_CV; r -= b * I_CV; t.W = F_IN(IN_CV) + (size_t)b * 512 * D; t.ldw = D; t.ldt = 512; nblk = 64; t.WT = (bf16*)(ws + WS_VTC + (size_t)b * 2048 * 512 * 2); t.tiled = 0; }
 #if CV_KPAIR
+        if (t.tiled && !CV_TILED_KPAIR) { const int kb = r / nblk; t.k0 = 64 * kb; t.n0 = 32 * (r - kb * nblk); return; }
+#if CV_KPAIR == 3
+        const int kbn_ = (t.kind == 2) ? 86 : (t.ldt == 512 ? 8 : 32);
+        const int w_ = r & 7, R_ = r >> 3, kp_ = R_ % (kbn_ >> 1), nbg_ = R_ / (kbn_ >> 1);
+        const int kb = 2 * kp_ + (w_ & 1); t.k0 = 64 * kb; t.n0 = 32 * (4 * nbg_ + (w_ >> 1));
+#else
         const int gsh_ = (CV_KPAIR == 2 && t.kind != 2) ? 2 : 1;
         const int q_ = r >> gsh_, kq_ = q_ / nblk; const int kb = (kq_ << gsh_) + (r & ((1 << gsh_) - 1)); t.k0 = 64 * kb; t.n0 = 32 * (q_ - kq_ * nblk);
+#endif
 #else
         const int kb = r / nblk; t.k0 = 64 * kb; t.n0 = 32 * (r - kb * nblk);
 #endif
@@ -964,7 +1025,13 @@
     const float* DEC = (const float*)(F_WS + WS_DEC); bf16* OB = (bf16*)(F_WS + WS_OB);
     LAS unsigned char* KDs = F.lds + GL_KD; LAS unsigned char* QTs = F.lds + GL_QT; LAS unsigned char* Ps = F.lds + GL_P; LAS float* DECs = (LAS float*)(F.lds + GL_DEC);
     const int vc = slice * 128 + wave_ * 16 + fr;
+#if VT_BLOCKED
+    const int tka_ = tok0 + 8 * fq, tkb_ = tka_ + 32;
+    const bf16* vtp = VT + ((size_t)(tka_ >> 6) * 2048 + h * 512 + vc) * 64 + (tka_ & 63);
+    const bf16* vtq = VT + ((size_t)(tkb_ >> 6) * 2048 + h * 512 + vc) * 64 + (tkb_ & 63);
+#else
     const bf16* vtp = VT + (size_t)(h * 512 + vc) * MP + tok0 + 8 * fq;
+#endif
     v4u rk[4], rq[4], rp; f32x4 rd;
 #define GL_LOAD(ch) do { const size_t u_ = (size_t)(ch) * 4 + h; \
         _Pragma("unroll") for (int i_ = 0; i_ < 4; ++i_) { const int idx_ = tid_ + 512 * i_; rk[i_] = *(const v4u*)(KDT + (u_ * 256 + (idx_ >> 3)) * 64 + (idx_ & 7) * 8); } \
@@ -981,8 +1048,12 @@
         GL_STORE();
         __syncthreads();
         if (c + 1 < nc) GL_LOAD(ch0 + c + 1);
+#if VT_BLOCKED
+        const bf16x8 vb0 = *(const bf16x8*)(vtp + (size_t)c * (tokstep >> 6) * 2048 * 64), vb1 = *(const bf16x8*)(vtq + (size_t)c * (tokstep >> 6) * 2048 * 64);
+#else
         const bf16* vt = vtp + (size_t)c * tokstep;
         const bf16x8 vb0 = *(const bf16x8*)vt, vb1 = *(const bf16x8*)(vt + 32);
+#endif
         if (WITH_O) {
             f32x4 o[4];
 #pragma unroll
```

Result: no change. 5.874 ms (-0.5%).
